# Optimization experiments

Hardware: AMD Instinct MI355X
Metric: run time of the kernel (lower is better)

The kernel has to match this reference:

```python
"""Hybrid decoder trunk: DEPTH post-norm (DeepNorm) layers, each = half-step SwiGLU FFN -> parallel-head-group token mixer (RG-LRU | chunkwise retention | S5 diagonal SSM) -> half-step SwiGLU FFN, every sub-layer modulated by adaLN shift/scale/gate from a per-sequence conditioning vector.

Inputs: x (BATCH, SEQ, D_MODEL) f32, c (BATCH, D_MODEL) f32, positions (BATCH, SEQ) int32, per-layer parameters stacked on a leading DEPTH axis.
Output: (BATCH, SEQ, D_MODEL).
"""
import math
import jax, jax.numpy as jnp
from jax import lax

D_MODEL = 1024
BATCH = 4
SEQ = 8192
DEPTH = 2

D_MIX = D_MODEL
D_LRU = 3 * D_MODEL // 8
D_RET = 3 * D_MODEL // 8
D_SSM = D_MIX - D_LRU - D_RET
LRU_HEADS = 6
LRU_BLOCK = D_LRU // LRU_HEADS
CONV_WIDTH = 4
LRU_C = 8.0
RET_HEADS = 6
RET_HEAD_DIM = D_RET // RET_HEADS
RET_CHUNK = 128
ROPE_BASE = 10000.0
SSM_GROUP = 16
SSM_GROUPS = D_SSM // SSM_GROUP
SSM_STATE = 64
D_FF = ((8 * D_MODEL // 3 + 255) // 256) * 256
N_IN = 2 * D_LRU + 4 * D_RET + D_SSM
SPLITS = (D_LRU, 2 * D_LRU, 2 * D_LRU + D_RET, 2 * D_LRU + 2 * D_RET,
          2 * D_LRU + 3 * D_RET, 2 * D_LRU + 4 * D_RET)
N_MOD = 9
DEEPNORM_ALPHA = (2.0 * DEPTH) ** 0.25
DEEPNORM_BETA = (8.0 * DEPTH) ** -0.25
MACARON_HALF = 0.5
LN_EPS = 1e-5


F32 = jnp.float32


def layer_norm(x, g, b):
    xf = x.astype(F32)
    mu = jnp.mean(xf, -1, keepdims=True)
    var = jnp.mean(jnp.square(xf - mu), -1, keepdims=True)
    return ((xf - mu) * lax.rsqrt(var + LN_EPS) * g.astype(F32) + b.astype(F32)).astype(x.dtype)


def modulate(x, shift, scale):
    return x * (1.0 + scale[:, None, :]) + shift[:, None, :]


def swiglu(h, w1, w3, w2):
    return (jax.nn.silu(h @ w1) * (h @ w3)) @ w2


def causal_conv(u, w, b):
    S = u.shape[1]
    up = jnp.pad(u, ((0, 0), (CONV_WIDTH - 1, 0), (0, 0)))
    out = b
    for k in range(CONV_WIDTH):
        out = out + up[:, k:k + S, :] * w[k]
    return out


def _linear_combine(e1, e2):
    a1, b1 = e1
    a2, b2 = e2
    return a1 * a2, a2 * b1 + b2


def rglru(u, w_a, b_a, w_x, b_x, lam):
    Bsz, S, _ = u.shape
    uh = u.reshape(Bsz, S, LRU_HEADS, LRU_BLOCK)
    r = jax.nn.sigmoid(jnp.einsum('bshi,hij->bshj', uh, w_a).reshape(Bsz, S, D_LRU) + b_a).astype(F32)
    i = jax.nn.sigmoid(jnp.einsum('bshi,hij->bshj', uh, w_x).reshape(Bsz, S, D_LRU) + b_x).astype(F32)
    log_a = -LRU_C * r * jax.nn.softplus(-lam.astype(F32))
    a = jnp.exp(log_a)
    bterm = jnp.sqrt(-jnp.expm1(2.0 * log_a)) * (i * u.astype(F32))
    _, h = lax.associative_scan(_linear_combine, (a, bterm), axis=1)
    return h.astype(u.dtype)


def rotary(t, pos):
    half = RET_HEAD_DIM // 2
    inv = ROPE_BASE ** (-jnp.arange(half, dtype=F32) / half)
    ang = pos.astype(F32)[..., None] * inv
    cos = jnp.cos(ang)[:, :, None, :]
    sin = jnp.sin(ang)[:, :, None, :]
    tf = t.astype(F32)
    t1, t2 = tf[..., :half], tf[..., half:]
    return jnp.concatenate([t1 * cos - t2 * sin, t2 * cos + t1 * sin], -1)


def retention(q, k, v, g, pos, gn_g, gn_b):
    Bsz, S, _ = q.shape
    H, Dh, C = RET_HEADS, RET_HEAD_DIM, RET_CHUNK
    NC = S // C
    qr = rotary(q.reshape(Bsz, S, H, Dh), pos)
    kr = rotary(k.reshape(Bsz, S, H, Dh), pos) * (Dh ** -0.5)
    vr = v.astype(F32).reshape(Bsz, S, H, Dh)

    def chunks(t):
        return t.reshape(Bsz, NC, C, H, Dh).transpose(0, 3, 1, 2, 4)

    qc, kc, vc = chunks(qr), chunks(kr), chunks(vr)
    log_gamma = jnp.log1p(-jnp.exp2(-5.0 - jnp.arange(H, dtype=F32)))
    idx = jnp.arange(C, dtype=F32)
    diff = idx[:, None] - idx[None, :]
    causal = diff >= 0
    decay_mask = jnp.where(causal, jnp.exp(log_gamma[:, None, None] * jnp.where(causal, diff, 0.0)), 0.0)
    scores = jnp.einsum('bhnqd,bhnkd->bhnqk', qc, kc) * decay_mask[:, None]
    o_inner = jnp.einsum('bhnqk,bhnkd->bhnqd', scores, vc)
    k_decay = jnp.exp(log_gamma[:, None] * (C - 1 - idx))
    kv = jnp.einsum('bhnkd,bhnke->bhnde', kc * k_decay[:, None, :, None], vc)
    chunk_decay = jnp.exp(log_gamma * C)[None, :, None, None]

    def step(state, kv_n):
        return chunk_decay * state + kv_n, state

    init = jnp.zeros((Bsz, H, Dh, Dh), F32)
    _, prev = lax.scan(step, init, kv.transpose(2, 0, 1, 3, 4))
    prev = prev.transpose(1, 2, 0, 3, 4)
    q_decay = jnp.exp(log_gamma[:, None] * (idx + 1.0))
    o_cross = jnp.einsum('bhnqd,bhnde->bhnqe', qc * q_decay[:, None, :, None], prev)
    o = o_inner + o_cross
    mu = jnp.mean(o, -1, keepdims=True)
    var = jnp.mean(jnp.square(o - mu), -1, keepdims=True)
    o = (o - mu) * lax.rsqrt(var + LN_EPS)
    o = o.transpose(0, 2, 3, 1, 4).reshape(Bsz, S, D_RET) * gn_g.astype(F32) + gn_b.astype(F32)
    return (jax.nn.silu(g.astype(F32)) * o).astype(q.dtype)


def _complex_combine(e1, e2):
    ar1, ai1, br1, bi1 = e1
    ar2, ai2, br2, bi2 = e2
    return (ar2 * ar1 - ai2 * ai1, ar2 * ai1 + ai2 * ar1,
            ar2 * br1 - ai2 * bi1 + br2, ar2 * bi1 + ai2 * br1 + bi2)


def s5(u, lam_re, lam_im, log_step, b_re, b_im, c_re, c_im, d_skip, w_glu, b_glu):
    Bsz, S, _ = u.shape
    uf = u.astype(F32).reshape(Bsz, S, SSM_GROUPS, SSM_GROUP)
    lr, li = lam_re.astype(F32), lam_im.astype(F32)
    dt = jnp.exp(log_step.astype(F32))[:, None]
    mag = jnp.exp(lr * dt)
    zr, zi = mag * jnp.cos(li * dt), mag * jnp.sin(li * dt)
    den = lr * lr + li * li
    er = ((zr - 1.0) * lr + zi * li) / den
    ei = (zi * lr - (zr - 1.0) * li) / den
    br, bi = b_re.astype(F32), b_im.astype(F32)
    bbar_re = er[..., None] * br - ei[..., None] * bi
    bbar_im = er[..., None] * bi + ei[..., None] * br
    bu_re = jnp.einsum('bsgh,gph->bsgp', uf, bbar_re)
    bu_im = jnp.einsum('bsgh,gph->bsgp', uf, bbar_im)
    a_re = jnp.broadcast_to(zr, (1, S, SSM_GROUPS, SSM_STATE))
    a_im = jnp.broadcast_to(zi, (1, S, SSM_GROUPS, SSM_STATE))
    _, _, xr, xi = lax.associative_scan(_complex_combine, (a_re, a_im, bu_re, bu_im), axis=1)
    y = (jnp.einsum('bsgp,ghp->bsgh', xr, c_re.astype(F32))
         - jnp.einsum('bsgp,ghp->bsgh', xi, c_im.astype(F32)))
    y = y.reshape(Bsz, S, D_SSM) + d_skip.astype(F32) * u.astype(F32)
    y = jax.nn.gelu(y)
    y = y * jax.nn.sigmoid(y @ w_glu.astype(F32) + b_glu.astype(F32))
    return y.astype(u.dtype)


def token_mixer(h, pos, w_in, conv_w, conv_b, lru_wa, lru_ba, lru_wx, lru_bx, lru_lam,
                ret_gn_g, ret_gn_b, ssm_lam_re, ssm_lam_im, ssm_log_step, ssm_b_re, ssm_b_im,
                ssm_c_re, ssm_c_im, ssm_d, ssm_w_glu, ssm_b_glu, w_out):
    z = h @ w_in
    u_lru, g_lru, q, k, v, g_ret, u_ssm = jnp.split(z, SPLITS, axis=-1)
    y_lru = rglru(causal_conv(u_lru, conv_w, conv_b), lru_wa, lru_ba, lru_wx, lru_bx, lru_lam) * jax.nn.gelu(g_lru)
    y_ret = retention(q, k, v, g_ret, pos, ret_gn_g, ret_gn_b)
    y_ssm = s5(u_ssm, ssm_lam_re, ssm_lam_im, ssm_log_step, ssm_b_re, ssm_b_im,
               ssm_c_re, ssm_c_im, ssm_d, ssm_w_glu, ssm_b_glu)
    return jnp.concatenate([y_lru, y_ret, y_ssm], axis=-1) @ w_out


def _normal(k, shape, scale):
    return jax.random.normal(k, shape, F32) * scale


def setup_inputs(seed: int = 0) -> dict:
    key = jax.random.key(seed)
    ks = iter(jax.random.split(key, 48))
    L, D, F = DEPTH, D_MODEL, D_FF
    G, P, Hs = SSM_GROUPS, SSM_STATE, SSM_GROUP
    x = _normal(next(ks), (BATCH, SEQ, D), 1.0)
    c = _normal(next(ks), (BATCH, D), 1.0)
    positions = jnp.broadcast_to(jnp.arange(SEQ, dtype=jnp.int32)[None, :], (BATCH, SEQ))
    u_lam = jax.random.uniform(next(ks), (L, D_LRU), F32, 0.9, 0.999)
    a0 = u_lam ** (1.0 / LRU_C)
    lru_lam = jnp.log(a0) - jnp.log1p(-a0)
    return {
        "x": x, "c": c, "positions": positions,
        "ada_w": _normal(next(ks), (L, D, N_MOD * D), 0.5 * D ** -0.5),
        "ada_b": _normal(next(ks), (L, N_MOD * D), 0.01),
        "ln_g": 1.0 + _normal(next(ks), (L, 3, D), 0.02),
        "ln_b": _normal(next(ks), (L, 3, D), 0.01),
        "ffn1_w1": _normal(next(ks), (L, D, F), D ** -0.5),
        "ffn1_w3": _normal(next(ks), (L, D, F), D ** -0.5),
        "ffn1_w2": _normal(next(ks), (L, F, D), DEEPNORM_BETA * F ** -0.5),
        "mix_w_in": _normal(next(ks), (L, D, N_IN), D ** -0.5),
        "conv_w": _normal(next(ks), (L, CONV_WIDTH, D_LRU), CONV_WIDTH ** -0.5),
        "conv_b": _normal(next(ks), (L, D_LRU), 0.01),
        "lru_wa": _normal(next(ks), (L, LRU_HEADS, LRU_BLOCK, LRU_BLOCK), LRU_BLOCK ** -0.5),
        "lru_ba": _normal(next(ks), (L, D_LRU), 0.01),
        "lru_wx": _normal(next(ks), (L, LRU_HEADS, LRU_BLOCK, LRU_BLOCK), LRU_BLOCK ** -0.5),
        "lru_bx": _normal(next(ks), (L, D_LRU), 0.01),
        "lru_lam": lru_lam,
        "ret_gn_g": 1.0 + _normal(next(ks), (L, D_RET), 0.02),
        "ret_gn_b": _normal(next(ks), (L, D_RET), 0.01),
        "ssm_lam_re": -0.5 + _normal(next(ks), (L, G, P), 0.005),
        "ssm_lam_im": math.pi * jnp.broadcast_to(jnp.arange(P, dtype=F32), (L, G, P)) + _normal(next(ks), (L, G, P), 0.005),
        "ssm_log_step": jax.random.uniform(next(ks), (L, G), F32, math.log(0.001), math.log(0.1)),
        "ssm_b_re": _normal(next(ks), (L, G, P, Hs), (2.0 * Hs) ** -0.5),
        "ssm_b_im": _normal(next(ks), (L, G, P, Hs), (2.0 * Hs) ** -0.5),
        "ssm_c_re": _normal(next(ks), (L, G, Hs, P), (2.0 * P) ** -0.5),
        "ssm_c_im": _normal(next(ks), (L, G, Hs, P), (2.0 * P) ** -0.5),
        "ssm_d": _normal(next(ks), (L, D_SSM), 1.0),
        "ssm_w_glu": _normal(next(ks), (L, D_SSM, D_SSM), D_SSM ** -0.5),
        "ssm_b_glu": _normal(next(ks), (L, D_SSM), 0.01),
        "mix_w_out": _normal(next(ks), (L, D_MIX, D), DEEPNORM_BETA * D_MIX ** -0.5),
        "ffn2_w1": _normal(next(ks), (L, D, F), D ** -0.5),
        "ffn2_w3": _normal(next(ks), (L, D, F), D ** -0.5),
        "ffn2_w2": _normal(next(ks), (L, F, D), DEEPNORM_BETA * F ** -0.5),
    }


def reference(x, c, positions, ada_w, ada_b, ln_g, ln_b, ffn1_w1, ffn1_w3, ffn1_w2,
              mix_w_in, conv_w, conv_b, lru_wa, lru_ba, lru_wx, lru_bx, lru_lam,
              ret_gn_g, ret_gn_b, ssm_lam_re, ssm_lam_im, ssm_log_step, ssm_b_re, ssm_b_im,
              ssm_c_re, ssm_c_im, ssm_d, ssm_w_glu, ssm_b_glu, mix_w_out,
              ffn2_w1, ffn2_w3, ffn2_w2):
    cond = jax.nn.silu(c)
    for l in range(DEPTH):
        mod = cond @ ada_w[l] + ada_b[l]
        sh1, sc1, gt1, sh2, sc2, gt2, sh3, sc3, gt3 = jnp.split(mod, N_MOD, axis=-1)
        f1 = swiglu(modulate(x, sh1, sc1), ffn1_w1[l], ffn1_w3[l], ffn1_w2[l])
        x = layer_norm(DEEPNORM_ALPHA * x + MACARON_HALF * gt1[:, None, :] * f1, ln_g[l, 0], ln_b[l, 0])
        m = token_mixer(modulate(x, sh2, sc2), positions, mix_w_in[l], conv_w[l], conv_b[l],
                        lru_wa[l], lru_ba[l], lru_wx[l], lru_bx[l], lru_lam[l],
                        ret_gn_g[l], ret_gn_b[l], ssm_lam_re[l], ssm_lam_im[l], ssm_log_step[l],
                        ssm_b_re[l], ssm_b_im[l], ssm_c_re[l], ssm_c_im[l], ssm_d[l],
                        ssm_w_glu[l], ssm_b_glu[l], mix_w_out[l])
        x = layer_norm(DEEPNORM_ALPHA * x + gt2[:, None, :] * m, ln_g[l, 1], ln_b[l, 1])
        f2 = swiglu(modulate(x, sh3, sc3), ffn2_w1[l], ffn2_w3[l], ffn2_w2[l])
        x = layer_norm(DEEPNORM_ALPHA * x + MACARON_HALF * gt3[:, None, :] * f2, ln_g[l, 2], ln_b[l, 2])
    return x
```

## Files before the change

### kernel.hip

```cpp
#include <hip/hip_runtime.h>
#include <hip/hip_cooperative_groups.h>
#include <cstdio>
#include <cstdint>
namespace cg = cooperative_groups;

#define LAS __attribute__((address_space(3)))
typedef unsigned short bf16;
typedef unsigned u32x4_t __attribute__((ext_vector_type(4)));
typedef unsigned u32x2_t __attribute__((ext_vector_type(2)));
typedef float f4_t __attribute__((ext_vector_type(4)));
typedef short s16x8_t __attribute__((ext_vector_type(8)));
typedef short s16x4_t __attribute__((ext_vector_type(4)));

constexpr int DM = 1024, NB_ = 4, SEQ = 8192, MTOK = NB_ * SEQ, NLAYER = 2, DFF = 2816, NIN = 2560;
constexpr int DLRU = 384, DRET = 384, DSSM = 256, NCH = 64, CHUNK = 128;
constexpr int ZC_ULRU = 0, ZC_GLRU = 384, ZC_Q = 768, ZC_K = 1152, ZC_V = 1536, ZC_GRET = 1920, ZC_USSM = 2304;
constexpr float ALPHA = 1.41421356237f, LNEPS = 1e-5f;

constexpr size_t MiB = 1u << 20;
constexpr size_t WS_MOD = 0, MOD_BYTES = (size_t)NLAYER * NB_ * 9 * DM * 4;
constexpr size_t WS_TAB = 1 * MiB;
constexpr size_t WS_SMALL = 9 * MiB;
constexpr size_t SM_WG = 0, SM_BCAT = 196608, SM_CCAT = 327680, SM_LZ = 458752, SM_WGLU = 524288;
constexpr size_t WS_W = 10 * MiB, W_LAYER = 40 * MiB;
constexpr size_t WO_13A = 0, WO_2A = 11 * MiB, WO_IN = 11 * MiB + 5632 * 1024, WO_OUT = WO_IN + 5 * MiB, WO_13B = WO_OUT + 2 * MiB, WO_2B = WO_13B + 11 * MiB;
constexpr size_t WS_CARRY = 90 * MiB, CA_LA = 0, CA_LH = 512 * 1024, CA_SR = 1 * MiB, CA_SI = 2 * MiB;
constexpr size_t WS_KV = 94 * MiB, WS_YS = 118 * MiB, WS_X = 134 * MiB, WS_H = 262 * MiB, WS_G = 326 * MiB, WS_END = 502 * MiB;
static_assert(WO_2B + 5632 * 1024 == W_LAYER, "weight map");

constexpr int LDS_BYTES = 131072 + 1024;

struct Params {
    const float* x; const float* c; const int* pos;
    const float* ada_w; const float* ada_b; const float* ln_g; const float* ln_b;
    const float* f1w1; const float* f1w3; const float* f1w2;
    const float* w_in; const float* conv_w; const float* conv_b;
    const float* lru_wa; const float* lru_ba; const float* lru_wx; const float* lru_bx; const float* lru_lam;
    const float* gn_g; const float* gn_b;
    const float* s_lre; const float* s_lim; const float* s_lstep; const float* s_bre; const float* s_bim; const float* s_cre; const float* s_cim; const float* s_d; const float* s_wglu; const float* s_bglu;
    const float* w_out; const float* f2w1; const float* f2w3; const float* f2w2;
    float* out; unsigned char* ws;
};

__device__ __forceinline__ unsigned f2bf(float f) { unsigned u = __builtin_bit_cast(unsigned, f); return (u + 0x7fffu + ((u >> 16) & 1u)) >> 16; }
__device__ __forceinline__ unsigned pk2(float lo, float hi) { return f2bf(lo) | (f2bf(hi) << 16); }
__device__ __forceinline__ float bflo(unsigned w) { return __uint_as_float(w << 16); }
__device__ __forceinline__ float bfhi(unsigned w) { return __uint_as_float(w & 0xffff0000u); }
__device__ __forceinline__ float bf1(bf16 h) { return __uint_as_float((unsigned)h << 16); }
__device__ __forceinline__ float fsigmoid(float x) { return __builtin_amdgcn_rcpf(1.f + __expf(-x)); }
__device__ __forceinline__ float fsilu(float x) { return x * fsigmoid(x); }
__device__ __forceinline__ float fgelu(float x) { return x * fsigmoid(1.5957691216f * (x + 0.044715f * x * x * x)); }
#define WAVE_SYNC() do { asm volatile("s_waitcnt lgkmcnt(0)" ::: "memory"); __builtin_amdgcn_wave_barrier(); asm volatile("" ::: "memory"); } while (0)

namespace pg8 {
#define PG8_LAS __attribute__((address_space(3)))
typedef unsigned short bf16_t;
typedef short bf16x8 __attribute__((ext_vector_type(8)));
typedef float f32x4 __attribute__((ext_vector_type(4)));
typedef unsigned u32x4 __attribute__((ext_vector_type(4)));
constexpr int BM = 256, BK = 64, HALF = 128, HTB = HALF * BK * 2  , STAGE_BYTES = 8 * HTB, NXCD = 8, WGM = 8;

__host__ __device__ __forceinline__ int lds_byte(int r, int c) { const int st = (r >> 4) * 2 + (c >> 5), rr = r & 15, cc = c & 31, ob = rr * 64 + cc * 2; return st * 1024 + (ob ^ (((ob >> 9) & 1) << 5)); }
__host__ __device__ __forceinline__ void stage_rc(int b, int& R, int& C) { const int st = b / 1024, sb = b % 1024, swz = sb ^ (((sb >> 9) & 1) << 5); R = (st >> 1) * 16 + swz / 64; C = (st & 1) * 32 + (swz % 64) / 2; }
__host__ __device__ __forceinline__ int perm32(int rho) { const int n = rho >> 4, i = rho & 15; return 8 * (i >> 2) + 4 * n + (i & 3); }

struct Unit { int pm, pn; };
struct Gemm { const bf16_t* A; const bf16_t* Bt; int M, N, K; };

struct StaticOrder {
    int nM, nN, nwg, G, c;
    __host__ __device__ void init(int M, int N, int G_, int c_) { nM = M / BM; nN = N / BM; nwg = nM * nN; G = G_; c = c_; }
    __host__ __device__ bool next(int i, Unit& u) const {
        const long L = (long)i * G + c; if (L >= nwg) return false;
        int wgid = (int)L; { const int q = nwg / NXCD, r = nwg % NXCD, xcd = wgid % NXCD, off = wgid / NXCD; wgid = (xcd < r ? xcd * (q + 1) : r * (q + 1) + (xcd - r) * q) + off; }
        const int nig = WGM * nN, gid = wgid / nig, fm = gid * WGM, gsz = (nM - fm) < WGM ? (nM - fm) : WGM;
        u.pm = fm + ((wgid % nig) % gsz); u.pn = (wgid % nig) / gsz; return true;
    }
    __device__ __forceinline__ void a_ready(const Unit&) const {}
    __device__ __forceinline__ void done(const Unit&) const {}
};

__device__ __forceinline__ unsigned cvt_pk_bf16(float lo, float hi) { unsigned r; asm volatile("v_cvt_pk_bf16_f32 %0, %1, %2" : "=v"(r) : "v"(lo), "v"(hi)); return r; }

struct EpiSwiglu {
    static constexpr bool PERM = true, AFTER_DRAIN = false;
    bf16_t* O; int ldo;
    __device__ __forceinline__ void operator()(const f32x4 (&acc)[2][2][4][2], const Unit& u, int wr, int wc, int fr, int fq) const {
        const int row0 = u.pm * BM + wr * 64 + fr, col0 = u.pn * HALF + wc * 32 + 8 * fq;
#pragma unroll
        for (int ai = 0; ai < 2; ++ai)
#pragma unroll
            for (int m = 0; m < 4; ++m) {
                bf16_t* rowp = O + (size_t)(row0 + ai * HALF + m * 16) * ldo + col0;
                const f32x4 g0 = acc[ai][0][m][0], g1 = acc[ai][0][m][1], u0 = acc[ai][1][m][0], u1 = acc[ai][1][m][1];
                u32x4 w;
                w.x = cvt_pk_bf16(fsilu(g0[0]) * u0[0], fsilu(g0[1]) * u0[1]); w.y = cvt_pk_bf16(fsilu(g0[2]) * u0[2], fsilu(g0[3]) * u0[3]);
                w.z = cvt_pk_bf16(fsilu(g1[0]) * u1[0], fsilu(g1[1]) * u1[1]); w.w = cvt_pk_bf16(fsilu(g1[2]) * u1[2], fsilu(g1[3]) * u1[3]);
                *(u32x4*)rowp = w;
            }
    }
};
struct EpiZ {
    static constexpr bool PERM = true, AFTER_DRAIN = false;
    bf16_t* O; const float* tab;
    __device__ __forceinline__ void operator()(const f32x4 (&acc)[2][2][4][2], const Unit& u, int wr, int wc, int fr, int fq) const {
        const int row0 = u.pm * BM + wr * 64 + fr, col0 = u.pn * BM + wc * 32 + 8 * fq;
        const bool rot = (u.pn >= 3 && u.pn <= 5);
#pragma unroll
        for (int ai = 0; ai < 2; ++ai)
#pragma unroll
            for (int m = 0; m < 4; ++m) {
                const int row = row0 + ai * HALF + m * 16;
#pragma unroll
                for (int bj = 0; bj < 2; ++bj) {
                    f32x4 v0 = acc[ai][bj][m][0], v1 = acc[ai][bj][m][1];
                    const int col = col0 + bj * HALF;
                    if (rot) {
                        const float* tp = tab + (size_t)row * 64 + (col & 63);
                        const f32x4 t0 = *(const f32x4*)tp, t1 = *(const f32x4*)(tp + 4);
                        f32x4 r0, r1;
                        r0[0] = v0[0] * t0[0] - v0[1] * t0[1]; r0[1] = v0[1] * t0[0] + v0[0] * t0[1];
                        r0[2] = v0[2] * t0[2] - v0[3] * t0[3]; r0[3] = v0[3] * t0[2] + v0[2] * t0[3];
                        r1[0] = v1[0] * t1[0] - v1[1] * t1[1]; r1[1] = v1[1] * t1[0] + v1[0] * t1[1];
                        r1[2] = v1[2] * t1[2] - v1[3] * t1[3]; r1[3] = v1[3] * t1[2] + v1[2] * t1[3];
                        v0 = r0; v1 = r1;
                    }
                    u32x4 w; w.x = cvt_pk_bf16(v0[0], v0[1]); w.y = cvt_pk_bf16(v0[2], v0[3]); w.z = cvt_pk_bf16(v1[0], v1[1]); w.w = cvt_pk_bf16(v1[2], v1[3]);
                    *(u32x4*)(O + (size_t)row * NIN + col) = w;
                }
            }
    }
};
struct EpiResid {
    static constexpr bool PERM = true, AFTER_DRAIN = false;
    const float* xin; float* out; const float* gate; float s;
    __device__ __forceinline__ void operator()(const f32x4 (&acc)[2][2][4][2], const Unit& u, int wr, int wc, int fr, int fq) const {
        const int row0 = u.pm * BM + wr * 64 + fr, col0 = u.pn * BM + wc * 32 + 8 * fq;
        const int b = (u.pm * BM) >> 13;
        f32x4 gv[2][2];
#pragma unroll
        for (int bj = 0; bj < 2; ++bj)
#pragma unroll
            for (int n = 0; n < 2; ++n) gv[bj][n] = *(const f32x4*)(gate + (size_t)b * 9216 + col0 + bj * HALF + 4 * n) * s;
#pragma unroll
        for (int ai = 0; ai < 2; ++ai)
#pragma unroll
            for (int m = 0; m < 4; ++m) {
                const size_t ro = (size_t)(row0 + ai * HALF + m * 16) * DM + col0;
#pragma unroll
                for (int bj = 0; bj < 2; ++bj)
#pragma unroll
                    for (int n = 0; n < 2; ++n) {
                        const f32x4 xi = *(const f32x4*)(xin + ro + bj * HALF + 4 * n);
                        *(f32x4*)(out + ro + bj * HALF + 4 * n) = xi * ALPHA + gv[bj][n] * acc[ai][bj][m][n];
                    }
            }
    }
};
struct EpiGlu {
    static constexpr bool PERM = true, AFTER_DRAIN = false;
    const bf16_t* YS; bf16_t* O; const float* bias;
    __device__ __forceinline__ void operator()(const f32x4 (&acc)[2][2][4][2], const Unit& u, int wr, int wc, int fr, int fq) const {
        const int row0 = u.pm * BM + wr * 64 + fr, col0 = wc * 32 + 8 * fq;
#pragma unroll
        for (int ai = 0; ai < 2; ++ai)
#pragma unroll
            for (int m = 0; m < 4; ++m) {
                const int row = row0 + ai * HALF + m * 16;
#pragma unroll
                for (int bj = 0; bj < 2; ++bj) {
                    const int col = col0 + bj * HALF;
                    const u32x4 yv = *(const u32x4*)(YS + (size_t)row * DSSM + col);
                    const f32x4 b0 = *(const f32x4*)(bias + col), b1 = *(const f32x4*)(bias + col + 4);
                    const f32x4 a0 = acc[ai][bj][m][0] + b0, a1 = acc[ai][bj][m][1] + b1;
                    u32x4 w;
                    w.x = cvt_pk_bf16(bflo(yv.x) * fsigmoid(a0[0]), bfhi(yv.x) * fsigmoid(a0[1])); w.y = cvt_pk_bf16(bflo(yv.y) * fsigmoid(a0[2]), bfhi(yv.y) * fsigmoid(a0[3]));
                    w.z = cvt_pk_bf16(bflo(yv.z) * fsigmoid(a1[0]), bfhi(yv.z) * fsigmoid(a1[1])); w.w = cvt_pk_bf16(bflo(yv.w) * fsigmoid(a1[2]), bfhi(yv.w) * fsigmoid(a1[3]));
                    *(u32x4*)(O + (size_t)row * DM + 768 + col) = w;
                }
            }
    }
};

template <class Epi, class Sched, bool ALIGN_EPI = false, bool SP2 = false>
__device__ __forceinline__ void gemm_phase(PG8_LAS unsigned char* lds, const Gemm g, const Sched& S, const Epi& E, const int tid) {
    const int wid = __builtin_amdgcn_readfirstlane(tid >> 6), lane = tid & 63, wr = wid >> 2, wc = wid & 3, fr = lane & 15, fq = lane >> 4;
    const int K = g.K, nt = K / BK;
    unsigned voffA[2], voffB[2];
#pragma unroll
    for (int i = 0; i < 2; ++i) { int R, C; stage_rc(tid * 16 + i * 8192, R, C); const int Rb = Epi::PERM ? ((R & ~31) + perm32(R & 31)) : R;
        voffA[i] = (unsigned)(R * K + C) * 2u; voffB[i] = (unsigned)(Rb * K + C) * 2u; }
    const size_t kstep = (size_t)(BK * 2);
    const size_t hstep = (size_t)HALF * K * 2;
    const size_t tstep = 2 * hstep;
    const unsigned ldsw = (unsigned)wid * 1024u;
    const int aoff = lds_byte(wr * 64 + fr, fq * 8), boff = lds_byte(wc * 32 + fr, fq * 8);
#define PG8_SA(b, h) (((b) * 2 + (h)) * HTB)
#define PG8_SB(b, h) ((4 + (b) * 2 + (h)) * HTB)
#define PG8_STAGE(bufoff, gbase, voff) do { _Pragma("unroll") for (int _i = 0; _i < 2; ++_i) \
        __builtin_amdgcn_global_load_lds((const unsigned*)((const char*)(gbase) + (voff)[_i]), (PG8_LAS unsigned*)(lds + (bufoff) + ldsw + _i * 8192), 16, 0, 0); } while (0)
#define PG8_LDA(dst, b, h) do { _Pragma("unroll") for (int m = 0; m < 4; ++m) _Pragma("unroll") for (int k = 0; k < 2; ++k) dst[m][k] = *(const PG8_LAS bf16x8*)(lds + PG8_SA(b, h) + aoff + m * 2048 + k * 1024); } while (0)
#define PG8_LDB(dst, b, h) do { _Pragma("unroll") for (int n = 0; n < 2; ++n) _Pragma("unroll") for (int k = 0; k < 2; ++k) dst[n][k] = *(const PG8_LAS bf16x8*)(lds + PG8_SB(b, h) + boff + n * 2048 + k * 1024); } while (0)
#define PG8_MMA(ai, bj, At, Bt) do { __builtin_amdgcn_s_setprio(1); _Pragma("unroll") for (int m = 0; m < 4; ++m) _Pragma("unroll") for (int n = 0; n < 2; ++n) _Pragma("unroll") for (int k = 0; k < 2; ++k) \
        acc[ai][bj][m][n] = __builtin_amdgcn_mfma_f32_16x16x32_bf16(Bt[n][k], At[m][k], acc[ai][bj][m][n], 0, 0, 0); __builtin_amdgcn_s_setprio(0); } while (0)
#define PG8_WAIT_V(n) asm volatile("s_waitcnt vmcnt(" #n ")" ::: "memory")
#define PG8_WAIT_L(n) asm volatile("s_waitcnt lgkmcnt(" #n ")" ::: "memory")
#define PG8_BAR __builtin_amdgcn_s_barrier()
#define PG8_SCHED __builtin_amdgcn_sched_barrier(0)
    Unit cur, nxt; int ui = 0;
    if (!S.next(0, cur)) return;
    f32x4 acc[2][2][4][2];
#pragma unroll
    for (int a = 0; a < 2; ++a)
#pragma unroll
        for (int b = 0; b < 2; ++b)
#pragma unroll
            for (int m = 0; m < 4; ++m)
#pragma unroll
                for (int n = 0; n < 2; ++n) acc[a][b][m][n] = (f32x4){0.f, 0.f, 0.f, 0.f};
    bf16x8 At[4][2], B0[2][2], B1[2][2];
    const char* cA = (const char*)g.A + (size_t)cur.pm * tstep; const char* cB = (const char*)g.Bt + (size_t)cur.pn * tstep;
    S.a_ready(cur);
    if constexpr (SP2) {
        PG8_STAGE(PG8_SB(0, 0), cB, voffB); PG8_STAGE(PG8_SB(0, 1), cB + hstep, voffB); PG8_STAGE(PG8_SA(0, 0), cA, voffA); PG8_STAGE(PG8_SA(0, 1), cA + hstep, voffA);
        if (wr == 1) PG8_BAR;
        PG8_WAIT_V(2); PG8_BAR;
        PG8_STAGE(PG8_SB(1, 0), cB + kstep, voffB); PG8_STAGE(PG8_SA(1, 0), cA + kstep, voffA); PG8_STAGE(PG8_SB(1, 1), cB + hstep + kstep, voffB);
        PG8_WAIT_V(6); PG8_BAR;
    } else {
        PG8_STAGE(PG8_SB(0, 0), cB, voffB); PG8_STAGE(PG8_SA(0, 0), cA, voffA); PG8_STAGE(PG8_SB(0, 1), cB + hstep, voffB); PG8_STAGE(PG8_SA(0, 1), cA + hstep, voffA);
        if (wr == 1) PG8_BAR;
        PG8_WAIT_V(4); PG8_BAR;
        PG8_STAGE(PG8_SB(1, 0), cB + kstep, voffB); PG8_STAGE(PG8_SA(1, 0), cA + kstep, voffA); PG8_STAGE(PG8_SB(1, 1), cB + hstep + kstep, voffB);
        PG8_WAIT_V(6); PG8_BAR;
    }
    for (;;) {
        const bool has_next = S.next(ui + 1, nxt);
        const char* nA = has_next ? (const char*)g.A + (size_t)nxt.pm * tstep : cA; const char* nB = has_next ? (const char*)g.Bt + (size_t)nxt.pn * tstep : cB;
        for (int t = 0; t < nt; t += 2) {
            const bool last = (t == nt - 2);
            const char* a1 = cA + (size_t)(t + 1) * kstep;
            const char* a2 = last ? nA : cA + (size_t)(t + 2) * kstep; const char* b2 = last ? nB : cB + (size_t)(t + 2) * kstep;
            const char* a3 = a2 + kstep; const char* b3 = b2 + kstep;
            if (last && has_next) S.a_ready(nxt);
            if constexpr (SP2) {
            PG8_LDB(B0, 0, 0); PG8_LDB(B1, 0, 1); PG8_SCHED; PG8_LDA(At, 0, 0); PG8_STAGE(PG8_SA(1, 1), a1 + hstep, voffA);
            PG8_WAIT_V(8); PG8_WAIT_L(0); PG8_BAR; PG8_MMA(0, 0, At, B0); PG8_MMA(0, 1, At, B1); PG8_BAR; PG8_SCHED;
            PG8_LDA(At, 0, 1); PG8_STAGE(PG8_SB(0, 0), b2, voffB); PG8_STAGE(PG8_SB(0, 1), b2 + hstep, voffB); PG8_STAGE(PG8_SA(0, 0), a2, voffA);
            PG8_WAIT_V(8); PG8_WAIT_L(0); PG8_BAR; PG8_MMA(1, 0, At, B0); PG8_MMA(1, 1, At, B1); PG8_BAR; PG8_SCHED;
            PG8_LDB(B0, 1, 0); PG8_LDB(B1, 1, 1); PG8_SCHED; PG8_LDA(At, 1, 0); PG8_STAGE(PG8_SA(0, 1), a2 + hstep, voffA);
            PG8_WAIT_V(8); PG8_WAIT_L(0); PG8_BAR; PG8_MMA(0, 0, At, B0); PG8_MMA(0, 1, At, B1); PG8_BAR; PG8_SCHED;
            PG8_LDA(At, 1, 1); PG8_STAGE(PG8_SB(1, 0), b3, voffB); PG8_STAGE(PG8_SB(1, 1), b3 + hstep, voffB); PG8_STAGE(PG8_SA(1, 0), a3, voffA);
            PG8_WAIT_V(8); PG8_WAIT_L(0); PG8_BAR; PG8_MMA(1, 0, At, B0); PG8_MMA(1, 1, At, B1); PG8_BAR; PG8_SCHED;
            } else {
            PG8_LDB(B0, 0, 0); PG8_SCHED; PG8_LDA(At, 0, 0); PG8_STAGE(PG8_SA(1, 1), a1 + hstep, voffA);
            PG8_WAIT_L(8); PG8_BAR; PG8_WAIT_L(0); PG8_MMA(0, 0, At, B0); PG8_BAR; PG8_SCHED;
            PG8_LDB(B1, 0, 1); PG8_STAGE(PG8_SB(0, 0), b2, voffB);
            PG8_BAR; PG8_WAIT_L(0); PG8_MMA(0, 1, At, B1); PG8_BAR;
            PG8_LDA(At, 0, 1); PG8_STAGE(PG8_SA(0, 0), a2, voffA);
            PG8_BAR; PG8_WAIT_L(0); PG8_MMA(1, 0, At, B0); PG8_BAR; PG8_SCHED;
            PG8_STAGE(PG8_SB(0, 1), b2 + hstep, voffB);
            PG8_WAIT_V(6); PG8_BAR; PG8_MMA(1, 1, At, B1); PG8_BAR;
            PG8_LDB(B0, 1, 0); PG8_SCHED; PG8_LDA(At, 1, 0); PG8_STAGE(PG8_SA(0, 1), a2 + hstep, voffA);
            PG8_WAIT_L(8); PG8_BAR; PG8_WAIT_L(0); PG8_MMA(0, 0, At, B0); PG8_BAR; PG8_SCHED;
            PG8_LDB(B1, 1, 1); PG8_STAGE(PG8_SB(1, 0), b3, voffB);
            PG8_BAR; PG8_WAIT_L(0); PG8_MMA(0, 1, At, B1); PG8_BAR;
            PG8_LDA(At, 1, 1); PG8_STAGE(PG8_SA(1, 0), a3, voffA);
            PG8_BAR; PG8_WAIT_L(0); PG8_MMA(1, 0, At, B0); PG8_BAR; PG8_SCHED;
            PG8_STAGE(PG8_SB(1, 1), b3 + hstep, voffB);
            PG8_WAIT_V(6); PG8_BAR; PG8_MMA(1, 1, At, B1); PG8_BAR;
            }
        }
        if constexpr (ALIGN_EPI) { if (wr == 0) PG8_BAR; }
        if constexpr (!Epi::AFTER_DRAIN) { E(acc, cur, wr, wc, fr, fq); S.done(cur); }
        if (!has_next) break;
#pragma unroll
        for (int a = 0; a < 2; ++a)
#pragma unroll
            for (int b = 0; b < 2; ++b)
#pragma unroll
                for (int m = 0; m < 4; ++m)
#pragma unroll
                    for (int n = 0; n < 2; ++n) acc[a][b][m][n] = (f32x4){0.f, 0.f, 0.f, 0.f};
        cur = nxt; cA = nA; cB = nB; ++ui;
        if constexpr (ALIGN_EPI) { if (wr == 1) PG8_BAR; }
    }
    PG8_WAIT_V(0);
    if constexpr (!ALIGN_EPI) { if (wr == 0) PG8_BAR; }
    PG8_BAR;
    if constexpr (Epi::AFTER_DRAIN) { E.fused(acc, cur, wr, wc, fr, fq, lds, wid, lane); S.done(cur); }
#undef PG8_SA
#undef PG8_SB
#undef PG8_STAGE
#undef PG8_LDA
#undef PG8_LDB
#undef PG8_MMA
#undef PG8_WAIT_V
#undef PG8_WAIT_L
#undef PG8_BAR
#undef PG8_SCHED
}
}

using pg8::f32x4;
typedef pg8::bf16x8 bf16x8;
#define MFMA16(a, b, c) __builtin_amdgcn_mfma_f32_16x16x32_bf16((a), (b), (c), 0, 0, 0)

__device__ __forceinline__ float wave_sum(float v) {
#pragma unroll
    for (int o = 1; o < 64; o <<= 1) v += __shfl_xor(v, o);
    return v;
}
__device__ __forceinline__ bf16x8 tr8(LAS const unsigned char* p0, LAS const unsigned char* p1) {
    const s16x4_t a = __builtin_amdgcn_ds_read_tr16_b64_v4i16((LAS s16x4_t*)p0);
    const s16x4_t b = __builtin_amdgcn_ds_read_tr16_b64_v4i16((LAS s16x4_t*)p1);
    return __builtin_shufflevector(a, b, 0, 1, 2, 3, 4, 5, 6, 7);
}
__device__ __forceinline__ bf16x8 pack8(f32x4 a, f32x4 b) {
    u32x4_t w; w.x = pk2(a[0], a[1]); w.y = pk2(a[2], a[3]); w.z = pk2(b[0], b[1]); w.w = pk2(b[2], b[3]);
    return __builtin_bit_cast(bf16x8, w);
}
__device__ __forceinline__ bf16x8 scale8(u32x4_t v, float s) {
    u32x4_t w; w.x = pk2(bflo(v.x) * s, bfhi(v.x) * s); w.y = pk2(bflo(v.y) * s, bfhi(v.y) * s); w.z = pk2(bflo(v.z) * s, bfhi(v.z) * s); w.w = pk2(bflo(v.w) * s, bfhi(v.w) * s);
    return __builtin_bit_cast(bf16x8, w);
}

__device__ __forceinline__ void tr_item(const float* W0, const float* W1, int K, int Nsrc, bf16* WT, int mode, LAS float* scr, int item, int nblk, int lane) {
    const int kb = item / nblk, nb = item % nblk, k0 = 64 * kb, n0 = 32 * nb;
    const int R = n0 + (lane & 31);
    const float* src = W0; int col = R; float sc = 1.f;
    if (mode == 1) { const int pn = R >> 8, bj = (R >> 7) & 1, cc = R & 127; src = bj ? W1 : W0; col = 128 * pn + cc; }
    else if (mode == 2) { if (R >= ZC_Q && R < ZC_V) { const int i = R & 63; col = (R & ~63) + (i >> 1) + 32 * (i & 1); if (R >= ZC_K) sc = 0.125f; } }
#pragma unroll 8
    for (int i = 0; i < 32; ++i) { const int kk = 2 * i + (lane >> 5); scr[kk * 33 + (lane & 31)] = src[(size_t)(k0 + kk) * Nsrc + col] * sc; }
    WAVE_SYNC();
    const int c = lane & 7;
#pragma unroll
    for (int j = 0; j < 4; ++j) { const int n = (lane >> 3) + 8 * j; const LAS float* s = scr + (8 * c) * 33 + n;
        u32x4_t o; o.x = pk2(s[0 * 33], s[1 * 33]); o.y = pk2(s[2 * 33], s[3 * 33]); o.z = pk2(s[4 * 33], s[5 * 33]); o.w = pk2(s[6 * 33], s[7 * 33]);
        *(u32x4_t*)(WT + (size_t)(n0 + n) * K + k0 + 8 * c) = o; }
    WAVE_SYNC();
}

__device__ __forceinline__ void prologue(const Params& p, LAS unsigned char* lds, int tid, int lane, int wave, int NBLK) {
    unsigned char* ws = p.ws;
    {
        LAS float* cond = (LAS float*)lds;
        for (int i = tid; i < NB_ * DM; i += 512) cond[i] = fsilu(p.c[i]);
        __syncthreads();
        float* mod = (float*)(ws + WS_MOD);
        for (int task = blockIdx.x; task < NLAYER * 18 * 16; task += NBLK) {
            const int l = task / 288, r = task % 288, jb = r / 16, ks = r % 16;
            const int j = jb * 512 + tid;
            const float* w = p.ada_w + (size_t)l * DM * 9216 + (size_t)(ks * 64) * 9216 + j;
            float a0 = 0.f, a1 = 0.f, a2 = 0.f, a3 = 0.f;
#pragma unroll 8
            for (int k = 0; k < 64; ++k) { const float wv = w[(size_t)k * 9216]; const int kk = ks * 64 + k;
                a0 += cond[kk] * wv; a1 += cond[DM + kk] * wv; a2 += cond[2 * DM + kk] * wv; a3 += cond[3 * DM + kk] * wv; }
            const float bb = (ks == 0) ? p.ada_b[l * 9216 + j] : 0.f;
            float* mo = mod + (size_t)l * NB_ * 9216 + j;
            atomicAdd(mo, a0 + bb); atomicAdd(mo + 9216, a1 + bb); atomicAdd(mo + 2 * 9216, a2 + bb); atomicAdd(mo + 3 * 9216, a3 + bb);
        }
        __syncthreads();
    }
    {
        LAS float* scr = (LAS float*)(lds + wave * 16384);
        const int gw = blockIdx.x * 8 + wave, NGW = NBLK * 8;
        constexpr int I13 = 16 * 176, I2 = 44 * 32, IIN = 16 * 80, IOUT = 16 * 32, IGLU = 4 * 8, IL = 2 * I13 + 2 * I2 + IIN + IOUT + IGLU;
        for (int it = gw; it < NLAYER * IL; it += NGW) {
            const int l = it / IL; int r = it % IL;
            unsigned char* wl = ws + WS_W + (size_t)l * W_LAYER;
            const size_t o13 = (size_t)l * DM * DFF, oin = (size_t)l * DM * NIN, oout = (size_t)l * DM * DM;
            if (r < I13) { tr_item(p.f1w1 + o13, p.f1w3 + o13, DM, DFF, (bf16*)(wl + WO_13A), 1, scr, r, 176, lane); continue; } r -= I13;
            if (r < I13) { tr_item(p.f2w1 + o13, p.f2w3 + o13, DM, DFF, (bf16*)(wl + WO_13B), 1, scr, r, 176, lane); continue; } r -= I13;
            if (r < I2) { tr_item(p.f1w2 + o13, nullptr, DFF, DM, (bf16*)(wl + WO_2A), 0, scr, r, 32, lane); continue; } r -= I2;
            if (r < I2) { tr_item(p.f2w2 + o13, nullptr, DFF, DM, (bf16*)(wl + WO_2B), 0, scr, r, 32, lane); continue; } r -= I2;
            if (r < IIN) { tr_item(p.w_in + oin, nullptr, DM, NIN, (bf16*)(wl + WO_IN), 2, scr, r, 80, lane); continue; } r -= IIN;
            if (r < IOUT) { tr_item(p.w_out + oout, nullptr, DM, DM, (bf16*)(wl + WO_OUT), 0, scr, r, 32, lane); continue; } r -= IOUT;
            tr_item(p.s_wglu + (size_t)l * DSSM * DSSM, nullptr, DSSM, DSSM, (bf16*)(ws + WS_SMALL + SM_WGLU) + (size_t)l * DSSM * DSSM, 0, scr, r, 8, lane);
        }
    }
    {
        const int gt = blockIdx.x * 512 + tid, NT = NBLK * 512;
        bf16* wg = (bf16*)(ws + WS_SMALL + SM_WG);
        for (int i = gt; i < NLAYER * 6 * 2 * 4096; i += NT) {
            const int ii = i & 63, jj = (i >> 6) & 63, gate = (i >> 12) & 1, lh = i >> 13;
            const float* src = gate ? p.lru_wx : p.lru_wa;
            wg[i] = (bf16)f2bf(src[(size_t)lh * 4096 + ii * 64 + jj]);
        }
        float* lz = (float*)(ws + WS_SMALL + SM_LZ); bf16* bc = (bf16*)(ws + WS_SMALL + SM_BCAT); bf16* cc = (bf16*)(ws + WS_SMALL + SM_CCAT);
        for (int i = gt; i < NLAYER * 16 * 64; i += NT) {
            const int pp = i & 63, lg = i >> 6;
            const float lr = p.s_lre[i], li = p.s_lim[i], dt = __expf(p.s_lstep[lg]);
            const float mag = __expf(lr * dt), zr = mag * cosf(li * dt), zi = mag * sinf(li * dt);
            const float den = lr * lr + li * li, er = ((zr - 1.f) * lr + zi * li) / den, ei = (zi * lr - (zr - 1.f) * li) / den;
            float pr = zr, pi = zi;
#pragma unroll
            for (int s = 0; s < 7; ++s) { const float nr = pr * pr - pi * pi, ni = 2.f * pr * pi; pr = nr; pi = ni; }
            lz[i * 4 + 0] = zr; lz[i * 4 + 1] = zi; lz[i * 4 + 2] = pr; lz[i * 4 + 3] = pi;
#pragma unroll
            for (int h = 0; h < 16; ++h) {
                const float br = p.s_bre[(size_t)i * 16 + h], bi = p.s_bim[(size_t)i * 16 + h];
                bc[((size_t)lg * 128 + pp) * 16 + h] = (bf16)f2bf(er * br - ei * bi);
                bc[((size_t)lg * 128 + 64 + pp) * 16 + h] = (bf16)f2bf(er * bi + ei * br);
            }
        }
        for (int i = gt; i < NLAYER * 16 * 16 * 64; i += NT) {
            const int pp = i & 63, lgh = i >> 6;
            cc[(size_t)lgh * 128 + pp] = (bf16)f2bf(p.s_cre[i]);
            cc[(size_t)lgh * 128 + 64 + pp] = (bf16)f2bf(-p.s_cim[i]);
        }
        float* tab = (float*)(ws + WS_TAB);
        for (int i = gt; i < MTOK * 32; i += NT) {
            const int f = i & 31, tok = i >> 5;
            const float inv = exp2f(-(float)f * (13.287712379549449f / 32.f));
            const float ang = (float)p.pos[tok] * inv;
            const double ad = (double)ang, nrev = __builtin_rint(ad * 0.15915494309189535);
            const float rr = (float)(ad - nrev * 6.283185307179586);
            tab[(size_t)i * 2] = cosf(rr); tab[(size_t)i * 2 + 1] = sinf(rr);
        }
    }
}

template <bool DO_LN>
__device__ __forceinline__ void ln_phase(const float* Y, float* Xout, bf16* Hout, const float* g, const float* bta, const float* sh, const float* sc, int gw, int NGW, int lane) {
    for (int m = gw; m < MTOK; m += NGW) {
        const f4_t* yr = (const f4_t*)(Y + (size_t)m * DM) + lane;
        f4_t v[4];
#pragma unroll
        for (int j = 0; j < 4; ++j) v[j] = yr[64 * j];
        if (DO_LN) {
            float s = 0.f;
#pragma unroll
            for (int j = 0; j < 4; ++j) s += (v[j].x + v[j].y) + (v[j].z + v[j].w);
            const float mean = wave_sum(s) * (1.f / DM); float s2 = 0.f;
#pragma unroll
            for (int j = 0; j < 4; ++j) { v[j] = v[j] - mean; s2 += (v[j].x * v[j].x + v[j].y * v[j].y) + (v[j].z * v[j].z + v[j].w * v[j].w); }
            const float rstd = 1.f / sqrtf(wave_sum(s2) * (1.f / DM) + LNEPS);
#pragma unroll
            for (int j = 0; j < 4; ++j) { const f4_t gg = ((const f4_t*)g)[lane + 64 * j], bb = ((const f4_t*)bta)[lane + 64 * j]; v[j] = v[j] * rstd * gg + bb; }
            if (Xout) {
                f4_t* xo = (f4_t*)(Xout + (size_t)m * DM) + lane;
#pragma unroll
                for (int j = 0; j < 4; ++j) xo[64 * j] = v[j];
            }
        }
        if (Hout) {
            const int b = m >> 13;
            const f4_t* shp = (const f4_t*)(sh + (size_t)b * 9216) + lane; const f4_t* scp = (const f4_t*)(sc + (size_t)b * 9216) + lane;
            u32x2_t* ho = (u32x2_t*)(Hout + (size_t)m * DM) + lane;
#pragma unroll
            for (int j = 0; j < 4; ++j) { const f4_t hv = v[j] * (scp[64 * j] + 1.f) + shp[64 * j]; u32x2_t o; o.x = pk2(hv.x, hv.y); o.y = pk2(hv.z, hv.w); ho[64 * j] = o; }
        }
    }
}

template <bool APPLY>
__device__ __forceinline__ void lru_task(const Params& p, int l, int task, LAS unsigned char* wl, int lane) {
    unsigned char* ws = p.ws;
    const int h = task % 6, bn = task / 6, n = bn & 63;
    const int tok0 = bn * CHUNK;
    const int c = h * 64 + lane, fr = lane & 15, fq = lane >> 4;
    const bf16* Z = (const bf16*)(ws + WS_G);
    bf16* Hb = (bf16*)(ws + WS_H);
    const float cw0 = p.conv_w[(l * 4 + 0) * DLRU + c], cw1 = p.conv_w[(l * 4 + 1) * DLRU + c], cw2 = p.conv_w[(l * 4 + 2) * DLRU + c], cw3 = p.conv_w[(l * 4 + 3) * DLRU + c];
    const float cb = p.conv_b[l * DLRU + c], ba = p.lru_ba[l * DLRU + c], bx = p.lru_bx[l * DLRU + c];
    const float sp8 = -8.f * log1pf(__expf(-p.lru_lam[l * DLRU + c]));
    bf16x8 Bw[2][4][2];
    {
        const bf16* wg = (const bf16*)(ws + WS_SMALL + SM_WG) + (size_t)(l * 6 + h) * 2 * 4096;
#pragma unroll
        for (int gt = 0; gt < 2; ++gt)
#pragma unroll
            for (int nt = 0; nt < 4; ++nt)
#pragma unroll
                for (int ks = 0; ks < 2; ++ks) Bw[gt][nt][ks] = *(const bf16x8*)(wg + gt * 4096 + (16 * nt + fr) * 64 + 32 * ks + 8 * fq);
    }
    float* LA = (float*)(ws + WS_CARRY + CA_LA); float* LH = (float*)(ws + WS_CARRY + CA_LH);
    float hst = APPLY ? LH[(size_t)bn * DLRU + c] : 0.f, ap = 1.f;
    float um3 = 0.f, um2 = 0.f, um1 = 0.f;
    if (n > 0) { um3 = bf1(Z[(size_t)(tok0 - 3) * NIN + ZC_ULRU + c]); um2 = bf1(Z[(size_t)(tok0 - 2) * NIN + ZC_ULRU + c]); um1 = bf1(Z[(size_t)(tok0 - 1) * NIN + ZC_ULRU + c]); }
    LAS bf16* Auc = (LAS bf16*)wl;
    LAS float* Rb = (LAS float*)(wl + 2304);
    LAS float* Ib = (LAS float*)(wl + 2304 + 4352);
#pragma unroll 1
    for (int st = 0; st < 8; ++st) {
        const int t0 = tok0 + 16 * st;
        float uc[16], gg[16];
        {
            float ur[16];
#pragma unroll
            for (int t = 0; t < 16; ++t) ur[t] = bf1(Z[(size_t)(t0 + t) * NIN + ZC_ULRU + c]);
            if (APPLY) {
#pragma unroll
                for (int t = 0; t < 16; ++t) gg[t] = bf1(Z[(size_t)(t0 + t) * NIN + ZC_GLRU + c]);
            }
#pragma unroll
            for (int t = 0; t < 16; ++t) {
                const float a3 = (t >= 3) ? ur[t - 3] : (t == 0 ? um3 : (t == 1 ? um2 : um1));
                const float a2 = (t >= 2) ? ur[t - 2] : (t == 0 ? um2 : um1);
                const float a1 = (t >= 1) ? ur[t - 1] : um1;
                uc[t] = cb + cw0 * a3 + cw1 * a2 + cw2 * a1 + cw3 * ur[t];
            }
            um3 = ur[13]; um2 = ur[14]; um1 = ur[15];
        }
#pragma unroll
        for (int t = 0; t < 16; ++t) Auc[t * 72 + lane] = (bf16)f2bf(uc[t]);
        WAVE_SYNC();
        {
            const bf16x8 A0 = *(const LAS bf16x8*)(Auc + fr * 72 + 8 * fq), A1 = *(const LAS bf16x8*)(Auc + fr * 72 + 32 + 8 * fq);
#pragma unroll
            for (int gt = 0; gt < 2; ++gt)
#pragma unroll
                for (int nt = 0; nt < 4; ++nt) {
                    f32x4 d = {0.f, 0.f, 0.f, 0.f};
                    d = MFMA16(A0, Bw[gt][nt][0], d); d = MFMA16(A1, Bw[gt][nt][1], d);
                    LAS float* dst = (gt ? Ib : Rb) + (4 * fq) * 68 + 16 * nt + fr;
                    dst[0] = d[0]; dst[68] = d[1]; dst[136] = d[2]; dst[204] = d[3];
                }
        }
        WAVE_SYNC();
#pragma unroll
        for (int t = 0; t < 16; ++t) {
            const float r = fsigmoid(Rb[t * 68 + lane] + ba), ig = fsigmoid(Ib[t * 68 + lane] + bx);
            const float la = sp8 * r, a = __expf(la);
            const float bt = sqrtf(fmaxf(-expm1f(2.f * la), 0.f)) * (ig * uc[t]);
            hst = a * hst + bt;
            if (APPLY) Hb[(size_t)(t0 + t) * DM + c] = (bf16)f2bf(hst * fgelu(gg[t]));
            else ap *= a;
        }
        WAVE_SYNC();
    }
    if (!APPLY) { LA[(size_t)bn * DLRU + c] = ap; LH[(size_t)bn * DLRU + c] = hst; }
}

template <bool APPLY>
__device__ __forceinline__ void s5_task(const Params& p, int l, int task, LAS unsigned char* wl, int lane) {
    unsigned char* ws = p.ws;
    const int g = task & 15, bn = task >> 4;
    const int tok0 = bn * CHUNK, fr = lane & 15, fq = lane >> 4;
    const bf16* Z = (const bf16*)(ws + WS_G);
    bf16* YS = (bf16*)(ws + WS_YS);
    const f4_t lzv = *(const f4_t*)((const float*)(ws + WS_SMALL + SM_LZ) + (size_t)((l * 16 + g) * 64 + lane) * 4);
    const float zr = lzv.x, zi = lzv.y;
    const bf16x8 zero8 = {0, 0, 0, 0, 0, 0, 0, 0};
    bf16x8 Bf[8];
    {
        const bf16* bc = (const bf16*)(ws + WS_SMALL + SM_BCAT) + (size_t)(l * 16 + g) * 128 * 16;
#pragma unroll
        for (int nt = 0; nt < 8; ++nt) Bf[nt] = (fq < 2) ? *(const bf16x8*)(bc + (16 * nt + fr) * 16 + 8 * fq) : zero8;
    }
    bf16x8 Cf[4]; float dsk = 0.f;
    if (APPLY) {
        const bf16* cc = (const bf16*)(ws + WS_SMALL + SM_CCAT) + (size_t)(l * 16 + g) * 16 * 128;
#pragma unroll
        for (int ks = 0; ks < 4; ++ks) Cf[ks] = *(const bf16x8*)(cc + fr * 128 + 32 * ks + 8 * fq);
        dsk = p.s_d[l * DSSM + 16 * g + fr];
    }
    float* SR = (float*)(ws + WS_CARRY + CA_SR); float* SI = (float*)(ws + WS_CARRY + CA_SI);
    const size_t cidx = (size_t)task * 64 + lane;
    float xr = APPLY ? SR[cidx] : 0.f, xi = APPLY ? SI[cidx] : 0.f;
    LAS float* Bu = (LAS float*)wl;
    LAS bf16* Xs = (LAS bf16*)(wl + 8448);
#pragma unroll 1
    for (int st = 0; st < 8; ++st) {
        const int t0 = tok0 + 16 * st;
        const bf16x8 A = (fq < 2) ? *(const bf16x8*)(Z + (size_t)(t0 + fr) * NIN + ZC_USSM + 16 * g + 8 * fq) : zero8;
#pragma unroll
        for (int nt = 0; nt < 8; ++nt) {
            f32x4 d = {0.f, 0.f, 0.f, 0.f};
            d = MFMA16(A, Bf[nt], d);
            LAS float* dst = Bu + (4 * fq) * 132 + 16 * nt + fr;
            dst[0] = d[0]; dst[132] = d[1]; dst[264] = d[2]; dst[396] = d[3];
        }
        WAVE_SYNC();
#pragma unroll
        for (int t = 0; t < 16; ++t) {
            const float bur = Bu[t * 132 + lane], bui = Bu[t * 132 + 64 + lane];
            const float nr = zr * xr - zi * xi + bur, ni = zr * xi + zi * xr + bui;
            xr = nr; xi = ni;
            if (APPLY) { Xs[t * 136 + lane] = (bf16)f2bf(xr); Xs[t * 136 + 64 + lane] = (bf16)f2bf(xi); }
        }
        if (APPLY) {
            WAVE_SYNC();
            f32x4 d = {0.f, 0.f, 0.f, 0.f};
#pragma unroll
            for (int ks = 0; ks < 4; ++ks) { const bf16x8 A2 = *(const LAS bf16x8*)(Xs + fr * 136 + 32 * ks + 8 * fq); d = MFMA16(A2, Cf[ks], d); }
#pragma unroll
            for (int j = 0; j < 4; ++j) {
                const int tok = t0 + 4 * fq + j;
                const float u = bf1(Z[(size_t)tok * NIN + ZC_USSM + 16 * g + fr]);
                YS[(size_t)tok * DSSM + 16 * g + fr] = (bf16)f2bf(fgelu(d[j] + dsk * u));
            }
        }
        WAVE_SYNC();
    }
    if (!APPLY) { SR[cidx] = xr; SI[cidx] = xi; }
}

template <bool KDECAY>
__device__ __forceinline__ void ret_stage(const Params& p, int tok0, int h, float l2g, LAS unsigned char* lds, int tid) {
    const bf16* Z = (const bf16*)(p.ws + WS_G);
#pragma unroll
    for (int i = 0; i < 2; ++i) {
        const int q = tid + 512 * i, row = q >> 3, ch = q & 7;
        const u32x4_t kv = *(const u32x4_t*)(Z + (size_t)(tok0 + row) * NIN + ZC_K + 64 * h + 8 * ch);
        const u32x4_t vv = *(const u32x4_t*)(Z + (size_t)(tok0 + row) * NIN + ZC_V + 64 * h + 8 * ch);
        if (KDECAY) { const float kd = exp2f(l2g * (float)(CHUNK - 1 - row)); *(LAS bf16x8*)(lds + row * 144 + ch * 16) = scale8(kv, kd); }
        else *(LAS u32x4_t*)(lds + row * 144 + ch * 16) = kv;
        *(LAS u32x4_t*)(lds + 18432 + row * 144 + ch * 16) = vv;
    }
}
__device__ __forceinline__ float ret_l2g(int h) { return log1pf(-exp2f(-5.f - (float)h)) * 1.4426950408889634f; }

__device__ __forceinline__ void ret_kv_task(const Params& p, int task, LAS unsigned char* lds, int tid, int lane, int wave) {
    const int h = task % 6, bn = task / 6, b = bn >> 6, n = bn & 63;
    const int tok0 = bn * CHUNK, fr = lane & 15, fq = lane >> 4;
    const float l2g = ret_l2g(h);
    ret_stage<true>(p, tok0, h, l2g, lds, tid);
    __syncthreads();
    const int et = wave >> 1, dt0 = 2 * (wave & 1);
    const int qp = fr >> 2, pp = fr & 3;
    f32x4 acc0 = {0.f, 0.f, 0.f, 0.f}, acc1 = {0.f, 0.f, 0.f, 0.f};
#pragma unroll
    for (int ks = 0; ks < 4; ++ks) {
        const int rowa = 32 * ks + 8 * fq + qp;
        LAS const unsigned char* vb = lds + 18432 + rowa * 144 + (16 * et + 4 * pp) * 2;
        const bf16x8 AV = tr8(vb, vb + 4 * 144);
        LAS const unsigned char* kb0 = lds + rowa * 144 + (16 * dt0 + 4 * pp) * 2;
        const bf16x8 BK0 = tr8(kb0, kb0 + 4 * 144), BK1 = tr8(kb0 + 32, kb0 + 32 + 4 * 144);
        acc0 = MFMA16(AV, BK0, acc0); acc1 = MFMA16(AV, BK1, acc1);
    }
    float* KV = (float*)(p.ws + WS_KV) + ((size_t)((b * 6 + h) * 64 + n)) * 4096;
#pragma unroll
    for (int j = 0; j < 4; ++j) { const int e = 16 * et + 4 * fq + j; KV[e * 64 + 16 * dt0 + fr] = acc0[j]; KV[e * 64 + 16 * dt0 + 16 + fr] = acc1[j]; }
    __syncthreads();
}

__device__ __forceinline__ void ret_out_task(const Params& p, int l, int task, LAS unsigned char* lds, int tid, int lane, int wave) {
    const int h = task % 6, bn = task / 6, b = bn >> 6, n = bn & 63;
    const int tok0 = bn * CHUNK, fr = lane & 15, fq = lane >> 4;
    const float l2g = ret_l2g(h);
    ret_stage<false>(p, tok0, h, l2g, lds, tid);
    const bf16* Z = (const bf16*)(p.ws + WS_G);
    bf16* Hb = (bf16*)(p.ws + WS_H);
    const int ql = 16 * wave + fr, tokq = tok0 + ql;
    const u32x4_t q0 = *(const u32x4_t*)(Z + (size_t)tokq * NIN + ZC_Q + 64 * h + 8 * fq), q1 = *(const u32x4_t*)(Z + (size_t)tokq * NIN + ZC_Q + 64 * h + 32 + 8 * fq);
    const bf16x8 Bq0 = __builtin_bit_cast(bf16x8, q0), Bq1 = __builtin_bit_cast(bf16x8, q1);
    const float qd = exp2f(l2g * (float)(ql + 1));
    const bf16x8 Bd0 = scale8(q0, qd), Bd1 = scale8(q1, qd);
    f32x4 accO[4];
    {
        const float* KV = (const float*)(p.ws + WS_KV) + ((size_t)((b * 6 + h) * 64 + n)) * 4096;
#pragma unroll
        for (int et = 0; et < 4; ++et) {
            const float* pr = KV + (16 * et + fr) * 64 + 8 * fq;
            const f32x4 a0 = *(const f32x4*)pr, a1 = *(const f32x4*)(pr + 4), a2 = *(const f32x4*)(pr + 32), a3 = *(const f32x4*)(pr + 36);
            f32x4 d = {0.f, 0.f, 0.f, 0.f};
            d = MFMA16(pack8(a0, a1), Bd0, d); d = MFMA16(pack8(a2, a3), Bd1, d);
            accO[et] = d;
        }
    }
    __syncthreads();
    const int qp = fr >> 2, pp = fr & 3;
    const int njb = (wave >> 1) + 1;
#pragma unroll 1
    for (int jb = 0; jb < njb; ++jb) {
        f32x4 St[2];
#pragma unroll
        for (int i = 0; i < 2; ++i) {
            const int kt = 2 * jb + i;
            LAS const unsigned char* kp = lds + (16 * kt + fr) * 144 + 16 * fq;
            const bf16x8 K0 = *(LAS const bf16x8*)kp, K1 = *(LAS const bf16x8*)(kp + 64);
            f32x4 d = {0.f, 0.f, 0.f, 0.f};
            d = MFMA16(K0, Bq0, d); d = MFMA16(K1, Bq1, d);
#pragma unroll
            for (int j = 0; j < 4; ++j) { const int diff = ql - (16 * kt + 4 * fq + j); d[j] = (diff >= 0) ? d[j] * exp2f(l2g * (float)diff) : 0.f; }
            St[i] = d;
        }
        const bf16x8 BS = pack8(St[0], St[1]);
        LAS const unsigned char* vb = lds + 18432 + (32 * jb + 4 * fq + qp) * 144 + (4 * pp) * 2;
#pragma unroll
        for (int et = 0; et < 4; ++et) { const bf16x8 AV = tr8(vb + 32 * et, vb + 32 * et + 16 * 144); accO[et] = MFMA16(AV, BS, accO[et]); }
    }
    float s = 0.f;
#pragma unroll
    for (int et = 0; et < 4; ++et) s += (accO[et][0] + accO[et][1]) + (accO[et][2] + accO[et][3]);
    s += __shfl_xor(s, 16); s += __shfl_xor(s, 32);
    const float mean = s * (1.f / 64.f); float s2 = 0.f;
#pragma unroll
    for (int et = 0; et < 4; ++et) { accO[et] = accO[et] - mean; s2 += (accO[et][0] * accO[et][0] + accO[et][1] * accO[et][1]) + (accO[et][2] * accO[et][2] + accO[et][3] * accO[et][3]); }
    s2 += __shfl_xor(s2, 16); s2 += __shfl_xor(s2, 32);
    const float rstd = 1.f / sqrtf(s2 * (1.f / 64.f) + LNEPS);
#pragma unroll
    for (int et = 0; et < 4; ++et) {
        const int e = 64 * h + 16 * et + 4 * fq;
        const f32x4 gg = *(const f32x4*)(p.gn_g + l * DRET + e), gb = *(const f32x4*)(p.gn_b + l * DRET + e);
        const u32x2_t gr = *(const u32x2_t*)(Z + (size_t)tokq * NIN + ZC_GRET + e);
        const f32x4 o = accO[et] * rstd * gg + gb;
        u32x2_t w; w.x = pk2(o[0] * fsilu(bflo(gr.x)), o[1] * fsilu(bfhi(gr.x))); w.y = pk2(o[2] * fsilu(bflo(gr.y)), o[3] * fsilu(bfhi(gr.y)));
        *(u32x2_t*)(Hb + (size_t)tokq * DM + DLRU + e) = w;
    }
    __syncthreads();
}

__device__ __forceinline__ void carry_phase(const Params& p, int l, int gt, int NT) {
    unsigned char* ws = p.ws;
    for (int idx = gt; idx < 98304 + 4096 + 1536; idx += NT) {
        if (idx < 98304) {
            const int bh = idx >> 12, ed = idx & 4095, h = bh % 6;
            const float cd = exp2f(ret_l2g(h) * 128.f);
            float* KV = (float*)(ws + WS_KV) + (size_t)bh * 64 * 4096 + ed;
            float st = 0.f;
#pragma unroll 8
            for (int n = 0; n < 64; ++n) { const float kv = KV[(size_t)n * 4096]; KV[(size_t)n * 4096] = st; st = cd * st + kv; }
        } else if (idx < 98304 + 4096) {
            const int i2 = idx - 98304, b = i2 >> 10, gp = i2 & 1023;
            const f4_t lzv = *(const f4_t*)((const float*)(ws + WS_SMALL + SM_LZ) + (size_t)(l * 1024 + gp) * 4);
            float* SR = (float*)(ws + WS_CARRY + CA_SR) + (size_t)b * 64 * 1024 + gp; float* SI = (float*)(ws + WS_CARRY + CA_SI) + (size_t)b * 64 * 1024 + gp;
            float xr = 0.f, xi = 0.f;
#pragma unroll 8
            for (int n = 0; n < 64; ++n) { const float er = SR[n * 1024], ei = SI[n * 1024]; SR[n * 1024] = xr; SI[n * 1024] = xi;
                const float nr = lzv.z * xr - lzv.w * xi + er, ni = lzv.z * xi + lzv.w * xr + ei; xr = nr; xi = ni; }
        } else {
            const int i2 = idx - 98304 - 4096, b = i2 / DLRU, c = i2 % DLRU;
            float* LA = (float*)(ws + WS_CARRY + CA_LA) + (size_t)b * 64 * DLRU + c; float* LH = (float*)(ws + WS_CARRY + CA_LH) + (size_t)b * 64 * DLRU + c;
            float hh = 0.f;
#pragma unroll 8
            for (int n = 0; n < 64; ++n) { const float a = LA[n * DLRU], e = LH[n * DLRU]; LH[n * DLRU] = hh; hh = a * hh + e; }
        }
    }
}

typedef const __attribute__((address_space(4))) Params* CP;
__device__ __forceinline__ const Params* fresh(CP q) { asm volatile("" : "+s"(q)); return (const Params*)q; }
__device__ __forceinline__ int fresh_tid(int wave_s) { int w = wave_s; unsigned z = 0; asm volatile("" : "+s"(w), "+s"(z)); return w * 64 + (int)__builtin_amdgcn_mbcnt_hi(~0u, __builtin_amdgcn_mbcnt_lo(~0u, z)); }
#define PH_BEGIN const Params& p = *fresh(pp); const int tid = fresh_tid(wave_s), lane = tid & 63, wave = __builtin_amdgcn_readfirstlane(tid >> 6); const int NBLK = gridDim.x, gw = blockIdx.x * 8 + wave, NGW = NBLK * 8; unsigned char* ws = p.ws; \
    float* X = (float*)(ws + WS_X); bf16* Hb = (bf16*)(ws + WS_H); bf16* G = (bf16*)(ws + WS_G); const float* mod = (const float*)(ws + WS_MOD); const unsigned char* wlay = ws + WS_W + (size_t)l * W_LAYER; const float* modl = mod + (size_t)l * NB_ * 9216; \
    LAS unsigned char* wl = lds + wave * 16384; (void)tid; (void)lane; (void)gw; (void)NGW; (void)X; (void)Hb; (void)G; (void)wlay; (void)modl; (void)wl;
#define GSYNC() cg::this_grid().sync()

template <int l>
__device__ __forceinline__ void layer_body(CP pp, LAS unsigned char* lds, int wave_s) {
        { PH_BEGIN pg8::Gemm g{Hb, (const bf16*)(wlay + WO_13A), MTOK, 2 * DFF, DM}; pg8::StaticOrder S; S.init(MTOK, 2 * DFF, NBLK, (int)blockIdx.x);
          pg8::EpiSwiglu E{G, DFF}; pg8::gemm_phase<pg8::EpiSwiglu, pg8::StaticOrder, true, true>(lds, g, S, E, tid); }
        GSYNC();
        { PH_BEGIN const float* xin = (l == 0) ? p.x : X;
          pg8::Gemm g{G, (const bf16*)(wlay + WO_2A), MTOK, DM, DFF}; pg8::StaticOrder S; S.init(MTOK, DM, NBLK, (int)blockIdx.x);
          pg8::EpiResid E{xin, X, modl + 2 * DM, 0.5f}; pg8::gemm_phase<pg8::EpiResid, pg8::StaticOrder, true, true>(lds, g, S, E, tid); }
        GSYNC();
        { PH_BEGIN ln_phase<true>(X, X, Hb, p.ln_g + (l * 3 + 0) * DM, p.ln_b + (l * 3 + 0) * DM, modl + 3 * DM, modl + 4 * DM, gw, NGW, lane); }
        GSYNC();
        { PH_BEGIN pg8::Gemm g{Hb, (const bf16*)(wlay + WO_IN), MTOK, NIN, DM}; pg8::StaticOrder S; S.init(MTOK, NIN, NBLK, (int)blockIdx.x);
          pg8::EpiZ E{G, (const float*)(ws + WS_TAB)}; pg8::gemm_phase<pg8::EpiZ, pg8::StaticOrder, true, true>(lds, g, S, E, tid); }
        GSYNC();
        { PH_BEGIN for (int t = blockIdx.x; t < 1536; t += NBLK) ret_kv_task(p, t, lds, tid, lane, wave); }
        { PH_BEGIN for (int t = gw; t < 1536; t += NGW) lru_task<false>(p, l, t, wl, lane); }
        { PH_BEGIN for (int t = gw; t < 4096; t += NGW) s5_task<false>(p, l, t, wl, lane); }
        GSYNC();
        { PH_BEGIN carry_phase(p, l, blockIdx.x * 512 + tid, NBLK * 512); }
        GSYNC();
        { PH_BEGIN for (int t = blockIdx.x; t < 1536; t += NBLK) ret_out_task(p, l, t, lds, tid, lane, wave); }
        { PH_BEGIN for (int t = gw; t < 1536; t += NGW) lru_task<true>(p, l, t, wl, lane); }
        { PH_BEGIN for (int t = gw; t < 4096; t += NGW) s5_task<true>(p, l, t, wl, lane); }
        GSYNC();
        { PH_BEGIN pg8::Gemm g{(const bf16*)(ws + WS_YS), (const bf16*)(ws + WS_SMALL + SM_WGLU) + (size_t)l * DSSM * DSSM, MTOK, DSSM, DSSM}; pg8::StaticOrder S; S.init(MTOK, DSSM, NBLK, (int)blockIdx.x);
          pg8::EpiGlu E{(const bf16*)(ws + WS_YS), Hb, p.s_bglu + l * DSSM}; pg8::gemm_phase<pg8::EpiGlu, pg8::StaticOrder, true, true>(lds, g, S, E, tid); }
        GSYNC();
        { PH_BEGIN pg8::Gemm g{Hb, (const bf16*)(wlay + WO_OUT), MTOK, DM, DM}; pg8::StaticOrder S; S.init(MTOK, DM, NBLK, (int)blockIdx.x);
          pg8::EpiResid E{X, X, modl + 5 * DM, 1.0f}; pg8::gemm_phase<pg8::EpiResid, pg8::StaticOrder, true, true>(lds, g, S, E, tid); }
        GSYNC();
        { PH_BEGIN ln_phase<true>(X, X, Hb, p.ln_g + (l * 3 + 1) * DM, p.ln_b + (l * 3 + 1) * DM, modl + 6 * DM, modl + 7 * DM, gw, NGW, lane); }
        GSYNC();
        { PH_BEGIN pg8::Gemm g{Hb, (const bf16*)(wlay + WO_13B), MTOK, 2 * DFF, DM}; pg8::StaticOrder S; S.init(MTOK, 2 * DFF, NBLK, (int)blockIdx.x);
          pg8::EpiSwiglu E{G, DFF}; pg8::gemm_phase<pg8::EpiSwiglu, pg8::StaticOrder, true, true>(lds, g, S, E, tid); }
        GSYNC();
        { PH_BEGIN pg8::Gemm g{G, (const bf16*)(wlay + WO_2B), MTOK, DM, DFF}; pg8::StaticOrder S; S.init(MTOK, DM, NBLK, (int)blockIdx.x);
          pg8::EpiResid E{X, X, modl + 8 * DM, 0.5f}; pg8::gemm_phase<pg8::EpiResid, pg8::StaticOrder, true, true>(lds, g, S, E, tid); }
        GSYNC();
        if (l == NLAYER - 1) {
            PH_BEGIN ln_phase<true>(X, p.out, nullptr, p.ln_g + (l * 3 + 2) * DM, p.ln_b + (l * 3 + 2) * DM, nullptr, nullptr, gw, NGW, lane);
        } else {
            { PH_BEGIN const float* modn = mod + (size_t)(l + 1) * NB_ * 9216;
              ln_phase<true>(X, X, Hb, p.ln_g + (l * 3 + 2) * DM, p.ln_b + (l * 3 + 2) * DM, modn + 0 * DM, modn + 1 * DM, gw, NGW, lane); }
        }
}

__global__ void __launch_bounds__(512, 2) mega_fwd(Params p_unused) {
    extern __shared__ __attribute__((aligned(16))) unsigned char lds_raw[];
    LAS unsigned char* lds = (LAS unsigned char*)lds_raw;
    CP pp = (CP)__builtin_amdgcn_kernarg_segment_ptr();
    const int wave_s = __builtin_amdgcn_readfirstlane(threadIdx.x >> 6);
    { const int l = 0; PH_BEGIN prologue(p, lds, tid, lane, wave, NBLK); }
    GSYNC();
    { const int l = 0; PH_BEGIN ln_phase<false>(p.x, nullptr, Hb, nullptr, nullptr, mod + 0 * DM, mod + 1 * DM, gw, NGW, lane); }
    GSYNC();
    layer_body<0>(pp, lds, wave_s);
    GSYNC();
    layer_body<1>(pp, lds, wave_s);
}

extern "C" void kernel_launch(void* const* d_in, const int* in_sizes, int n_in, void* d_out, int out_size, void* d_ws, size_t ws_size, hipStream_t stream) {
    static int grid_blocks = 0;
    if (grid_blocks == 0) {
        if (n_in != 34 || in_sizes[0] != MTOK * DM || out_size != MTOK * DM || ws_size < WS_END) {
            fprintf(stderr, "kernel_launch: unexpected shapes (n_in %d, in0 %d, out %d, ws %zu; need ws >= %zu); nothing launched\n", n_in, n_in > 0 ? in_sizes[0] : -1, out_size, ws_size, (size_t)WS_END);
            grid_blocks = -1; return;
        }
        int dev = 0, cus = 0, per_cu = 0;
        hipGetDevice(&dev);
        hipDeviceGetAttribute(&cus, hipDeviceAttributeMultiprocessorCount, dev);
        hipFuncSetAttribute((const void*)mega_fwd, hipFuncAttributeMaxDynamicSharedMemorySize, LDS_BYTES);
        hipOccupancyMaxActiveBlocksPerMultiprocessor(&per_cu, (const void*)mega_fwd, 512, LDS_BYTES);
        if (per_cu < 1) { fprintf(stderr, "kernel_launch: occupancy query returned %d\n", per_cu); per_cu = 1; }
        grid_blocks = cus * 1;
        (void)hipGetLastError();
    }
    if (grid_blocks < 0) return;
    hipMemsetAsync((unsigned char*)d_ws + WS_MOD, 0, MOD_BYTES, stream);
    Params p{};
    const float** fp = (const float**)&p;
    for (int i = 0; i < 34; ++i) fp[i] = (const float*)d_in[i];
    p.pos = (const int*)d_in[2];
    p.out = (float*)d_out; p.ws = (unsigned char*)d_ws;
    void* args[] = {&p};
    hipError_t e = hipLaunchCooperativeKernel((const void*)mega_fwd, dim3(grid_blocks), dim3(512), args, LDS_BYTES, stream);
    if (e != hipSuccess) fprintf(stderr, "cooperative launch failed: %s (grid %d)\n", hipGetErrorString(e), grid_blocks);
}
```

Measured before the change: 4.380 ms.

## Prefetch mixer inputs, pair retention heads per block, fold SSM skip into MFMA

Retention KV/output tasks now handle two heads per block. The next task's K/V tiles are prefetched into registers while the current one computes, and the causal query tiles are mirrored so work is balanced across waves. LRU tasks software-pipeline the next 16-token slice of u/gate loads, and S5 preloads all input fragments and folds the D-skip term into an MFMA with a diagonal matrix. The decay coefficient is computed as 1-a² instead of expm1, and a few unroll pragmas change. Probe hooks that repeat phases for timing are added but disabled by default. The cost is more register pressure and a small precision change from rounding D to bf16.

```diff
diff --git a/kernel.hip b/kernel.hip
--- a/kernel.hip
+++ b/kernel.hip
@@ -1,3 +1,4 @@
+#define PROBE 0
 #include <hip/hip_runtime.h>
 #include <hip/hip_cooperative_groups.h>
 #include <cstdio>
@@ -331,7 +332,7 @@
     const float* src = W0; int col = R; float sc = 1.f;
     if (mode == 1) { const int pn = R >> 8, bj = (R >> 7) & 1, cc = R & 127; src = bj ? W1 : W0; col = 128 * pn + cc; }
     else if (mode == 2) { if (R >= ZC_Q && R < ZC_V) { const int i = R & 63; col = (R & ~63) + (i >> 1) + 32 * (i & 1); if (R >= ZC_K) sc = 0.125f; } }
-#pragma unroll 8
+#pragma unroll
     for (int i = 0; i < 32; ++i) { const int kk = 2 * i + (lane >> 5); scr[kk * 33 + (lane & 31)] = src[(size_t)(k0 + kk) * Nsrc + col] * sc; }
     WAVE_SYNC();
     const int c = lane & 7;
@@ -354,7 +355,7 @@
             const int j = jb * 512 + tid;
             const float* w = p.ada_w + (size_t)l * DM * 9216 + (size_t)(ks * 64) * 9216 + j;
             float a0 = 0.f, a1 = 0.f, a2 = 0.f, a3 = 0.f;
-#pragma unroll 8
+#pragma unroll 16
             for (int k = 0; k < 64; ++k) { const float wv = w[(size_t)k * 9216]; const int kk = ks * 64 + k;
                 a0 += cond[kk] * wv; a1 += cond[DM + kk] * wv; a2 += cond[2 * DM + kk] * wv; a3 += cond[3 * DM + kk] * wv; }
             const float bb = (ks == 0) ? p.ada_b[l * 9216 + j] : 0.f;
@@ -463,6 +464,18 @@
     const int c = h * 64 + lane, fr = lane & 15, fq = lane >> 4;
     const bf16* Z = (const bf16*)(ws + WS_G);
     bf16* Hb = (bf16*)(ws + WS_H);
+    bf16 un[16], gn[16];
+    {
+        const bf16* zu = Z + (size_t)tok0 * NIN + ZC_ULRU + c;
+#pragma unroll
+        for (int t = 0; t < 16; ++t) un[t] = zu[(size_t)t * NIN];
+        if (APPLY) {
+#pragma unroll
+            for (int t = 0; t < 16; ++t) gn[t] = zu[(size_t)t * NIN + (ZC_GLRU - ZC_ULRU)];
+        }
+    }
+    float um3 = 0.f, um2 = 0.f, um1 = 0.f;
+    if (n > 0) { um3 = bf1(Z[(size_t)(tok0 - 3) * NIN + ZC_ULRU + c]); um2 = bf1(Z[(size_t)(tok0 - 2) * NIN + ZC_ULRU + c]); um1 = bf1(Z[(size_t)(tok0 - 1) * NIN + ZC_ULRU + c]); }
     const float cw0 = p.conv_w[(l * 4 + 0) * DLRU + c], cw1 = p.conv_w[(l * 4 + 1) * DLRU + c], cw2 = p.conv_w[(l * 4 + 2) * DLRU + c], cw3 = p.conv_w[(l * 4 + 3) * DLRU + c];
     const float cb = p.conv_b[l * DLRU + c], ba = p.lru_ba[l * DLRU + c], bx = p.lru_bx[l * DLRU + c];
     const float sp8 = -8.f * log1pf(__expf(-p.lru_lam[l * DLRU + c]));
@@ -478,8 +491,6 @@
     }
     float* LA = (float*)(ws + WS_CARRY + CA_LA); float* LH = (float*)(ws + WS_CARRY + CA_LH);
     float hst = APPLY ? LH[(size_t)bn * DLRU + c] : 0.f, ap = 1.f;
-    float um3 = 0.f, um2 = 0.f, um1 = 0.f;
-    if (n > 0) { um3 = bf1(Z[(size_t)(tok0 - 3) * NIN + ZC_ULRU + c]); um2 = bf1(Z[(size_t)(tok0 - 2) * NIN + ZC_ULRU + c]); um1 = bf1(Z[(size_t)(tok0 - 1) * NIN + ZC_ULRU + c]); }
     LAS bf16* Auc = (LAS bf16*)wl;
     LAS float* Rb = (LAS float*)(wl + 2304);
     LAS float* Ib = (LAS float*)(wl + 2304 + 4352);
@@ -490,16 +501,19 @@
         {
             float ur[16];
 #pragma unroll
-            for (int t = 0; t < 16; ++t) ur[t] = bf1(Z[(size_t)(t0 + t) * NIN + ZC_ULRU + c]);
+            for (int t = 0; t < 16; ++t) { ur[t] = bf1(un[t]); if (APPLY) gg[t] = bf1(gn[t]); }
+            const bf16* zu = Z + (size_t)(t0 + (st < 7 ? 16 : 0)) * NIN + ZC_ULRU + c;
+#pragma unroll
+            for (int t = 0; t < 16; ++t) un[t] = zu[(size_t)t * NIN];
             if (APPLY) {
 #pragma unroll
-                for (int t = 0; t < 16; ++t) gg[t] = bf1(Z[(size_t)(t0 + t) * NIN + ZC_GLRU + c]);
+                for (int t = 0; t < 16; ++t) gn[t] = zu[(size_t)t * NIN + (ZC_GLRU - ZC_ULRU)];
             }
 #pragma unroll
             for (int t = 0; t < 16; ++t) {
-                const float a3 = (t >= 3) ? ur[t - 3] : (t == 0 ? um3 : (t == 1 ? um2 : um1));
-                const float a2 = (t >= 2) ? ur[t - 2] : (t == 0 ? um2 : um1);
-                const float a1 = (t >= 1) ? ur[t - 1] : um1;
+                const float a3 = (t >= 3) ? ur[t >= 3 ? t - 3 : 0] : (t == 0 ? um3 : (t == 1 ? um2 : um1));
+                const float a2 = (t >= 2) ? ur[t >= 2 ? t - 2 : 0] : (t == 0 ? um2 : um1);
+                const float a1 = (t >= 1) ? ur[t >= 1 ? t - 1 : 0] : um1;
                 uc[t] = cb + cw0 * a3 + cw1 * a2 + cw2 * a1 + cw3 * ur[t];
             }
             um3 = ur[13]; um2 = ur[14]; um1 = ur[15];
@@ -523,8 +537,8 @@
 #pragma unroll
         for (int t = 0; t < 16; ++t) {
             const float r = fsigmoid(Rb[t * 68 + lane] + ba), ig = fsigmoid(Ib[t * 68 + lane] + bx);
-            const float la = sp8 * r, a = __expf(la);
-            const float bt = sqrtf(fmaxf(-expm1f(2.f * la), 0.f)) * (ig * uc[t]);
+            const float a = __expf(sp8 * r);
+            const float bt = sqrtf(fmaxf(1.f - a * a, 0.f)) * (ig * uc[t]);
             hst = a * hst + bt;
             if (APPLY) Hb[(size_t)(t0 + t) * DM + c] = (bf16)f2bf(hst * fgelu(gg[t]));
             else ap *= a;
@@ -541,31 +555,36 @@
     const int tok0 = bn * CHUNK, fr = lane & 15, fq = lane >> 4;
     const bf16* Z = (const bf16*)(ws + WS_G);
     bf16* YS = (bf16*)(ws + WS_YS);
+    const bf16x8 zero8 = {0, 0, 0, 0, 0, 0, 0, 0};
+    bf16x8 Aall[8];
+#pragma unroll
+    for (int st = 0; st < 8; ++st) Aall[st] = (fq < 2) ? *(const bf16x8*)(Z + (size_t)(tok0 + 16 * st + fr) * NIN + ZC_USSM + 16 * g + 8 * fq) : zero8;
     const f4_t lzv = *(const f4_t*)((const float*)(ws + WS_SMALL + SM_LZ) + (size_t)((l * 16 + g) * 64 + lane) * 4);
     const float zr = lzv.x, zi = lzv.y;
-    const bf16x8 zero8 = {0, 0, 0, 0, 0, 0, 0, 0};
     bf16x8 Bf[8];
     {
         const bf16* bc = (const bf16*)(ws + WS_SMALL + SM_BCAT) + (size_t)(l * 16 + g) * 128 * 16;
 #pragma unroll
         for (int nt = 0; nt < 8; ++nt) Bf[nt] = (fq < 2) ? *(const bf16x8*)(bc + (16 * nt + fr) * 16 + 8 * fq) : zero8;
     }
-    bf16x8 Cf[4]; float dsk = 0.f;
+    bf16x8 Cf[4], Df = zero8;
     if (APPLY) {
         const bf16* cc = (const bf16*)(ws + WS_SMALL + SM_CCAT) + (size_t)(l * 16 + g) * 16 * 128;
 #pragma unroll
         for (int ks = 0; ks < 4; ++ks) Cf[ks] = *(const bf16x8*)(cc + fr * 128 + 32 * ks + 8 * fq);
-        dsk = p.s_d[l * DSSM + 16 * g + fr];
+        const short dv = (short)f2bf(p.s_d[l * DSSM + 16 * g + fr]);
+#pragma unroll
+        for (int j = 0; j < 8; ++j) Df[j] = (8 * fq + j == fr) ? dv : (short)0;
     }
     float* SR = (float*)(ws + WS_CARRY + CA_SR); float* SI = (float*)(ws + WS_CARRY + CA_SI);
     const size_t cidx = (size_t)task * 64 + lane;
     float xr = APPLY ? SR[cidx] : 0.f, xi = APPLY ? SI[cidx] : 0.f;
     LAS float* Bu = (LAS float*)wl;
     LAS bf16* Xs = (LAS bf16*)(wl + 8448);
-#pragma unroll 1
+#pragma unroll
     for (int st = 0; st < 8; ++st) {
         const int t0 = tok0 + 16 * st;
-        const bf16x8 A = (fq < 2) ? *(const bf16x8*)(Z + (size_t)(t0 + fr) * NIN + ZC_USSM + 16 * g + 8 * fq) : zero8;
+        const bf16x8 A = Aall[st];
 #pragma unroll
         for (int nt = 0; nt < 8; ++nt) {
             f32x4 d = {0.f, 0.f, 0.f, 0.f};
@@ -584,68 +603,80 @@
         if (APPLY) {
             WAVE_SYNC();
             f32x4 d = {0.f, 0.f, 0.f, 0.f};
+            d = MFMA16(A, Df, d);
 #pragma unroll
             for (int ks = 0; ks < 4; ++ks) { const bf16x8 A2 = *(const LAS bf16x8*)(Xs + fr * 136 + 32 * ks + 8 * fq); d = MFMA16(A2, Cf[ks], d); }
 #pragma unroll
-            for (int j = 0; j < 4; ++j) {
-                const int tok = t0 + 4 * fq + j;
-                const float u = bf1(Z[(size_t)tok * NIN + ZC_USSM + 16 * g + fr]);
-                YS[(size_t)tok * DSSM + 16 * g + fr] = (bf16)f2bf(fgelu(d[j] + dsk * u));
-            }
+            for (int j = 0; j < 4; ++j) YS[(size_t)(t0 + 4 * fq + j) * DSSM + 16 * g + fr] = (bf16)f2bf(fgelu(d[j]));
         }
         WAVE_SYNC();
     }
     if (!APPLY) { SR[cidx] = xr; SI[cidx] = xi; }
 }
 
+__device__ __forceinline__ float ret_l2g(int h) { return log1pf(-exp2f(-5.f - (float)h)) * 1.4426950408889634f; }
+struct RetRegs { u32x4_t k[2][2], v[2][2]; };
+__device__ __forceinline__ void ret_fetch(const Params& p, int task, int tid, RetRegs& R) {
+    const bf16* Z = (const bf16*)(p.ws + WS_G);
+    const int hp = task % 3, bn = task / 3, tok0 = bn * CHUNK;
+#pragma unroll
+    for (int hh = 0; hh < 2; ++hh)
+#pragma unroll
+        for (int i = 0; i < 2; ++i) {
+            const int q = tid + 512 * i, row = q >> 3, ch = q & 7;
+            const bf16* zp = Z + (size_t)(tok0 + row) * NIN + 64 * (2 * hp + hh) + 8 * ch;
+            R.k[hh][i] = *(const u32x4_t*)(zp + ZC_K); R.v[hh][i] = *(const u32x4_t*)(zp + ZC_V);
+        }
+}
 template <bool KDECAY>
-__device__ __forceinline__ void ret_stage(const Params& p, int tok0, int h, float l2g, LAS unsigned char* lds, int tid) {
-    const bf16* Z = (const bf16*)(p.ws + WS_G);
-#pragma unroll
-    for (int i = 0; i < 2; ++i) {
-        const int q = tid + 512 * i, row = q >> 3, ch = q & 7;
-        const u32x4_t kv = *(const u32x4_t*)(Z + (size_t)(tok0 + row) * NIN + ZC_K + 64 * h + 8 * ch);
-        const u32x4_t vv = *(const u32x4_t*)(Z + (size_t)(tok0 + row) * NIN + ZC_V + 64 * h + 8 * ch);
-        if (KDECAY) { const float kd = exp2f(l2g * (float)(CHUNK - 1 - row)); *(LAS bf16x8*)(lds + row * 144 + ch * 16) = scale8(kv, kd); }
-        else *(LAS u32x4_t*)(lds + row * 144 + ch * 16) = kv;
-        *(LAS u32x4_t*)(lds + 18432 + row * 144 + ch * 16) = vv;
-    }
-}
-__device__ __forceinline__ float ret_l2g(int h) { return log1pf(-exp2f(-5.f - (float)h)) * 1.4426950408889634f; }
-
-__device__ __forceinline__ void ret_kv_task(const Params& p, int task, LAS unsigned char* lds, int tid, int lane, int wave) {
-    const int h = task % 6, bn = task / 6, b = bn >> 6, n = bn & 63;
-    const int tok0 = bn * CHUNK, fr = lane & 15, fq = lane >> 4;
-    const float l2g = ret_l2g(h);
-    ret_stage<true>(p, tok0, h, l2g, lds, tid);
-    __syncthreads();
+__device__ __forceinline__ void ret_put(const RetRegs& R, int hp, LAS unsigned char* lds, int tid) {
+#pragma unroll
+    for (int hh = 0; hh < 2; ++hh)
+#pragma unroll
+        for (int i = 0; i < 2; ++i) {
+            const int q = tid + 512 * i, row = q >> 3, ch = q & 7;
+            LAS unsigned char* dst = lds + hh * 36864 + row * 144 + ch * 16;
+            if (KDECAY) { const float kd = exp2f(ret_l2g(2 * hp + hh) * (float)(CHUNK - 1 - row)); *(LAS bf16x8*)dst = scale8(R.k[hh][i], kd); }
+            else *(LAS u32x4_t*)dst = R.k[hh][i];
+            *(LAS u32x4_t*)(dst + 18432) = R.v[hh][i];
+        }
+}
+
+__device__ __forceinline__ void ret_kv_compute(const Params& p, int task, LAS unsigned char* lds, int lane, int wave) {
+    const int hp = task % 3, bn = task / 3, b = bn >> 6, n = bn & 63;
+    const int fr = lane & 15, fq = lane >> 4;
     const int et = wave >> 1, dt0 = 2 * (wave & 1);
     const int qp = fr >> 2, pp = fr & 3;
-    f32x4 acc0 = {0.f, 0.f, 0.f, 0.f}, acc1 = {0.f, 0.f, 0.f, 0.f};
-#pragma unroll
-    for (int ks = 0; ks < 4; ++ks) {
-        const int rowa = 32 * ks + 8 * fq + qp;
-        LAS const unsigned char* vb = lds + 18432 + rowa * 144 + (16 * et + 4 * pp) * 2;
-        const bf16x8 AV = tr8(vb, vb + 4 * 144);
-        LAS const unsigned char* kb0 = lds + rowa * 144 + (16 * dt0 + 4 * pp) * 2;
-        const bf16x8 BK0 = tr8(kb0, kb0 + 4 * 144), BK1 = tr8(kb0 + 32, kb0 + 32 + 4 * 144);
-        acc0 = MFMA16(AV, BK0, acc0); acc1 = MFMA16(AV, BK1, acc1);
-    }
-    float* KV = (float*)(p.ws + WS_KV) + ((size_t)((b * 6 + h) * 64 + n)) * 4096;
-#pragma unroll
-    for (int j = 0; j < 4; ++j) { const int e = 16 * et + 4 * fq + j; KV[e * 64 + 16 * dt0 + fr] = acc0[j]; KV[e * 64 + 16 * dt0 + 16 + fr] = acc1[j]; }
-    __syncthreads();
-}
-
-__device__ __forceinline__ void ret_out_task(const Params& p, int l, int task, LAS unsigned char* lds, int tid, int lane, int wave) {
-    const int h = task % 6, bn = task / 6, b = bn >> 6, n = bn & 63;
-    const int tok0 = bn * CHUNK, fr = lane & 15, fq = lane >> 4;
+#pragma unroll
+    for (int hh = 0; hh < 2; ++hh) {
+        const int h = 2 * hp + hh;
+        LAS const unsigned char* img = lds + hh * 36864;
+        f32x4 acc0 = {0.f, 0.f, 0.f, 0.f}, acc1 = {0.f, 0.f, 0.f, 0.f};
+#pragma unroll
+        for (int ks = 0; ks < 4; ++ks) {
+            const int rowa = 32 * ks + 8 * fq + qp;
+            LAS const unsigned char* vb = img + 18432 + rowa * 144 + (16 * et + 4 * pp) * 2;
+            const bf16x8 AV = tr8(vb, vb + 4 * 144);
+            LAS const unsigned char* kb0 = img + rowa * 144 + (16 * dt0 + 4 * pp) * 2;
+            const bf16x8 BK0 = tr8(kb0, kb0 + 4 * 144), BK1 = tr8(kb0 + 32, kb0 + 32 + 4 * 144);
+            acc0 = MFMA16(AV, BK0, acc0); acc1 = MFMA16(AV, BK1, acc1);
+        }
+        float* KV = (float*)(p.ws + WS_KV) + ((size_t)((b * 6 + h) * 64 + n)) * 4096;
+#pragma unroll
+        for (int j = 0; j < 4; ++j) { const int e = 16 * et + 4 * fq + j; KV[e * 64 + 16 * dt0 + fr] = acc0[j]; KV[e * 64 + 16 * dt0 + 16 + fr] = acc1[j]; }
+    }
+}
+
+__device__ __forceinline__ void ret_out_tile(const Params& p, int l, int bn, int h, int qt, LAS const unsigned char* img, int lane) {
+    const int b = bn >> 6, n = bn & 63, tok0 = bn * CHUNK, fr = lane & 15, fq = lane >> 4;
     const float l2g = ret_l2g(h);
-    ret_stage<false>(p, tok0, h, l2g, lds, tid);
     const bf16* Z = (const bf16*)(p.ws + WS_G);
     bf16* Hb = (bf16*)(p.ws + WS_H);
-    const int ql = 16 * wave + fr, tokq = tok0 + ql;
+    const int ql = 16 * qt + fr, tokq = tok0 + ql;
     const u32x4_t q0 = *(const u32x4_t*)(Z + (size_t)tokq * NIN + ZC_Q + 64 * h + 8 * fq), q1 = *(const u32x4_t*)(Z + (size_t)tokq * NIN + ZC_Q + 64 * h + 32 + 8 * fq);
+    u32x2_t gr[4];
+#pragma unroll
+    for (int et = 0; et < 4; ++et) gr[et] = *(const u32x2_t*)(Z + (size_t)tokq * NIN + ZC_GRET + 64 * h + 16 * et + 4 * fq);
     const bf16x8 Bq0 = __builtin_bit_cast(bf16x8, q0), Bq1 = __builtin_bit_cast(bf16x8, q1);
     const float qd = exp2f(l2g * (float)(ql + 1));
     const bf16x8 Bd0 = scale8(q0, qd), Bd1 = scale8(q1, qd);
@@ -661,16 +692,15 @@
             accO[et] = d;
         }
     }
-    __syncthreads();
     const int qp = fr >> 2, pp = fr & 3;
-    const int njb = (wave >> 1) + 1;
+    const int njb = (qt >> 1) + 1;
 #pragma unroll 1
     for (int jb = 0; jb < njb; ++jb) {
         f32x4 St[2];
 #pragma unroll
         for (int i = 0; i < 2; ++i) {
             const int kt = 2 * jb + i;
-            LAS const unsigned char* kp = lds + (16 * kt + fr) * 144 + 16 * fq;
+            LAS const unsigned char* kp = img + (16 * kt + fr) * 144 + 16 * fq;
             const bf16x8 K0 = *(LAS const bf16x8*)kp, K1 = *(LAS const bf16x8*)(kp + 64);
             f32x4 d = {0.f, 0.f, 0.f, 0.f};
             d = MFMA16(K0, Bq0, d); d = MFMA16(K1, Bq1, d);
@@ -679,7 +709,7 @@
             St[i] = d;
         }
         const bf16x8 BS = pack8(St[0], St[1]);
-        LAS const unsigned char* vb = lds + 18432 + (32 * jb + 4 * fq + qp) * 144 + (4 * pp) * 2;
+        LAS const unsigned char* vb = img + 18432 + (32 * jb + 4 * fq + qp) * 144 + (4 * pp) * 2;
 #pragma unroll
         for (int et = 0; et < 4; ++et) { const bf16x8 AV = tr8(vb + 32 * et, vb + 32 * et + 16 * 144); accO[et] = MFMA16(AV, BS, accO[et]); }
     }
@@ -696,12 +726,29 @@
     for (int et = 0; et < 4; ++et) {
         const int e = 64 * h + 16 * et + 4 * fq;
         const f32x4 gg = *(const f32x4*)(p.gn_g + l * DRET + e), gb = *(const f32x4*)(p.gn_b + l * DRET + e);
-        const u32x2_t gr = *(const u32x2_t*)(Z + (size_t)tokq * NIN + ZC_GRET + e);
         const f32x4 o = accO[et] * rstd * gg + gb;
-        u32x2_t w; w.x = pk2(o[0] * fsilu(bflo(gr.x)), o[1] * fsilu(bfhi(gr.x))); w.y = pk2(o[2] * fsilu(bflo(gr.y)), o[3] * fsilu(bfhi(gr.y)));
+        u32x2_t w; w.x = pk2(o[0] * fsilu(bflo(gr[et].x)), o[1] * fsilu(bfhi(gr[et].x))); w.y = pk2(o[2] * fsilu(bflo(gr[et].y)), o[3] * fsilu(bfhi(gr[et].y)));
         *(u32x2_t*)(Hb + (size_t)tokq * DM + DLRU + e) = w;
     }
-    __syncthreads();
+}
+
+template <bool OUT>
+__device__ __forceinline__ void ret_phase(const Params& p, int l, LAS unsigned char* lds, int tid, int lane, int wave, int NBLK) {
+    int task = blockIdx.x;
+    if (task >= 768) return;
+    RetRegs R; ret_fetch(p, task, tid, R);
+    for (; task < 768; task += NBLK) {
+        const int hp = task % 3, bn = task / 3;
+        ret_put<!OUT>(R, hp, lds, tid);
+        const int nxt = task + NBLK;
+        if (nxt < 768) ret_fetch(p, nxt, tid, R);
+        __syncthreads();
+        if (OUT) {
+            ret_out_tile(p, l, bn, 2 * hp, wave, lds, lane);
+            ret_out_tile(p, l, bn, 2 * hp + 1, 7 - wave, lds + 36864, lane);
+        } else ret_kv_compute(p, task, lds, lane, wave);
+        __syncthreads();
+    }
 }
 
 __device__ __forceinline__ void carry_phase(const Params& p, int l, int gt, int NT) {
@@ -739,11 +786,15 @@
     float* X = (float*)(ws + WS_X); bf16* Hb = (bf16*)(ws + WS_H); bf16* G = (bf16*)(ws + WS_G); const float* mod = (const float*)(ws + WS_MOD); const unsigned char* wlay = ws + WS_W + (size_t)l * W_LAYER; const float* modl = mod + (size_t)l * NB_ * 9216; \
     LAS unsigned char* wl = lds + wave * 16384; (void)tid; (void)lane; (void)gw; (void)NGW; (void)X; (void)Hb; (void)G; (void)wlay; (void)modl; (void)wl;
 #define GSYNC() cg::this_grid().sync()
+#ifndef PROBE
+#define PROBE 0
+#endif
 
 template <int l>
 __device__ __forceinline__ void layer_body(CP pp, LAS unsigned char* lds, int wave_s) {
         { PH_BEGIN pg8::Gemm g{Hb, (const bf16*)(wlay + WO_13A), MTOK, 2 * DFF, DM}; pg8::StaticOrder S; S.init(MTOK, 2 * DFF, NBLK, (int)blockIdx.x);
-          pg8::EpiSwiglu E{G, DFF}; pg8::gemm_phase<pg8::EpiSwiglu, pg8::StaticOrder, true, true>(lds, g, S, E, tid); }
+          pg8::EpiSwiglu E{G, DFF}; pg8::gemm_phase<pg8::EpiSwiglu, pg8::StaticOrder, true, true>(lds, g, S, E, tid);
+          if (PROBE == 1) { GSYNC(); pg8::gemm_phase<pg8::EpiSwiglu, pg8::StaticOrder, true, true>(lds, g, S, E, tid); } }
         GSYNC();
         { PH_BEGIN const float* xin = (l == 0) ? p.x : X;
           pg8::Gemm g{G, (const bf16*)(wlay + WO_2A), MTOK, DM, DFF}; pg8::StaticOrder S; S.init(MTOK, DM, NBLK, (int)blockIdx.x);
@@ -752,17 +803,26 @@
         { PH_BEGIN ln_phase<true>(X, X, Hb, p.ln_g + (l * 3 + 0) * DM, p.ln_b + (l * 3 + 0) * DM, modl + 3 * DM, modl + 4 * DM, gw, NGW, lane); }
         GSYNC();
         { PH_BEGIN pg8::Gemm g{Hb, (const bf16*)(wlay + WO_IN), MTOK, NIN, DM}; pg8::StaticOrder S; S.init(MTOK, NIN, NBLK, (int)blockIdx.x);
-          pg8::EpiZ E{G, (const float*)(ws + WS_TAB)}; pg8::gemm_phase<pg8::EpiZ, pg8::StaticOrder, true, true>(lds, g, S, E, tid); }
-        GSYNC();
-        { PH_BEGIN for (int t = blockIdx.x; t < 1536; t += NBLK) ret_kv_task(p, t, lds, tid, lane, wave); }
+          pg8::EpiZ E{G, (const float*)(ws + WS_TAB)}; pg8::gemm_phase<pg8::EpiZ, pg8::StaticOrder, true, true>(lds, g, S, E, tid);
+          if (PROBE == 1) { GSYNC(); pg8::gemm_phase<pg8::EpiZ, pg8::StaticOrder, true, true>(lds, g, S, E, tid); } }
+        GSYNC();
+        { PH_BEGIN ret_phase<false>(p, l, lds, tid, lane, wave, NBLK); }
         { PH_BEGIN for (int t = gw; t < 1536; t += NGW) lru_task<false>(p, l, t, wl, lane); }
         { PH_BEGIN for (int t = gw; t < 4096; t += NGW) s5_task<false>(p, l, t, wl, lane); }
+        if (PROBE == 2) { GSYNC();
+        { PH_BEGIN ret_phase<false>(p, l, lds, tid, lane, wave, NBLK); }
+        { PH_BEGIN for (int t = gw; t < 1536; t += NGW) lru_task<false>(p, l, t, wl, lane); }
+        { PH_BEGIN for (int t = gw; t < 4096; t += NGW) s5_task<false>(p, l, t, wl, lane); } }
         GSYNC();
         { PH_BEGIN carry_phase(p, l, blockIdx.x * 512 + tid, NBLK * 512); }
         GSYNC();
-        { PH_BEGIN for (int t = blockIdx.x; t < 1536; t += NBLK) ret_out_task(p, l, t, lds, tid, lane, wave); }
+        { PH_BEGIN ret_phase<true>(p, l, lds, tid, lane, wave, NBLK); }
         { PH_BEGIN for (int t = gw; t < 1536; t += NGW) lru_task<true>(p, l, t, wl, lane); }
         { PH_BEGIN for (int t = gw; t < 4096; t += NGW) s5_task<true>(p, l, t, wl, lane); }
+        if (PROBE == 2) { GSYNC();
+        { PH_BEGIN ret_phase<true>(p, l, lds, tid, lane, wave, NBLK); }
+        { PH_BEGIN for (int t = gw; t < 1536; t += NGW) lru_task<true>(p, l, t, wl, lane); }
+        { PH_BEGIN for (int t = gw; t < 4096; t += NGW) s5_task<true>(p, l, t, wl, lane); } }
         GSYNC();
         { PH_BEGIN pg8::Gemm g{(const bf16*)(ws + WS_YS), (const bf16*)(ws + WS_SMALL + SM_WGLU) + (size_t)l * DSSM * DSSM, MTOK, DSSM, DSSM}; pg8::StaticOrder S; S.init(MTOK, DSSM, NBLK, (int)blockIdx.x);
           pg8::EpiGlu E{(const bf16*)(ws + WS_YS), Hb, p.s_bglu + l * DSSM}; pg8::gemm_phase<pg8::EpiGlu, pg8::StaticOrder, true, true>(lds, g, S, E, tid); }
```

Result: faster. 4.162 ms (-5.0%).
